# Performance work log

Measured on AMD Instinct MI355X. Metric: run time of the kernel, lower is better.

## Reference

```python
"""Hybrid diffusion / flow-matching backbone: DEPTH layers over latent tokens plus an un-noised context prefix.

Inputs:
  x      (BATCH, SEQ, D_MODEL)     latent tokens on a flattened grid (row = t // GRID_W, col = t % GRID_W)
  c      (BATCH, D_MODEL)          conditioning vector (timestep + pooled condition)
  ctx    (BATCH, CTX_LEN, D_MODEL) context tokens (no grid, no position)
  c_ctx  (D_MODEL,)                learned modulation vector for context tokens
  plus per-layer parameters.
Even layers: multi-head latent attention (A) and differential attention (B) as parallel head groups
(one combined input projection, concatenated heads, one output projection).
Odd layers: grouped-query attention with QK-norm and 2-D axial rotary (C).
Every layer: PEER product-key single-neuron expert FFN.
Each sub-layer: pre-RMSNorm, adaLN shift/scale, gated residual.
Output: latent stream (BATCH, SEQ, D_MODEL).
"""
import math
import jax, jax.numpy as jnp
from jax import lax
import numpy as np

D_MODEL = 2048
BATCH = 2
SEQ = 8192
DEPTH = 4

GRID_W = 64
CTX_LEN = 256
Q_BLOCK = 128
ROPE_BASE = 10000.0
EPS = 1e-6
N_EVEN = (DEPTH + 1) // 2
N_ODD = DEPTH // 2

A_HEADS = 8
A_Q_LORA = 768
A_KV_LORA = 512
A_NOPE = 128
A_ROPE = 64
A_V = 128
A_QK = A_NOPE + A_ROPE

B_HEADS = 8
B_DIM = 64
B_V = 2 * B_DIM

AB_SIZES = (A_Q_LORA, A_KV_LORA, A_ROPE, B_HEADS * 2 * B_DIM, B_HEADS * 2 * B_DIM, B_HEADS * B_V)
AB_IN = sum(AB_SIZES)
AB_OUT = A_HEADS * A_V + B_HEADS * B_V

C_HEADS = 16
C_KV_HEADS = 4
C_GROUP = C_HEADS // C_KV_HEADS
C_DIM = 128
C_IN = (C_HEADS + 2 * C_KV_HEADS) * C_DIM
C_OUT = C_HEADS * C_DIM

P_HEADS = 8
N_KEYS = 128
N_EXPERTS = N_KEYS * N_KEYS
P_DQ = 256
P_TOPK = 16
P_CHUNK = 128


def rmsnorm(x, g):
    xf = x.astype(jnp.float32)
    y = xf * lax.rsqrt(jnp.mean(xf * xf, axis=-1, keepdims=True) + EPS)
    return (y * g.astype(jnp.float32)).astype(x.dtype)


def modulate(h, shift, scale):
    return h * (1 + scale) + shift


def axial_angles(rows, rot_dim):
    n_freq = rot_dim // 4
    freqs = ROPE_BASE ** (-jnp.arange(n_freq, dtype=jnp.float32) / n_freq)
    row = jnp.broadcast_to(jnp.arange(rows, dtype=jnp.float32)[:, None], (rows, GRID_W)).reshape(-1)
    col = jnp.broadcast_to(jnp.arange(GRID_W, dtype=jnp.float32)[None, :], (rows, GRID_W)).reshape(-1)
    return row[:, None] * freqs, col[:, None] * freqs


def rope_half(x, ang):
    half = x.shape[-1] // 2
    a = ang.reshape((ang.shape[0],) + (1,) * (x.ndim - 3) + (ang.shape[-1],))
    cos = jnp.cos(a).astype(x.dtype)
    sin = jnp.sin(a).astype(x.dtype)
    x1, x2 = x[..., :half], x[..., half:]
    return jnp.concatenate([x1 * cos - x2 * sin, x1 * sin + x2 * cos], axis=-1)


def axial_rope(x, ang):
    row_ang, col_ang = ang
    half = x.shape[-1] // 2
    return jnp.concatenate([rope_half(x[..., :half], row_ang), rope_half(x[..., half:], col_ang)], axis=-1)


def sweep_query_blocks(fn, q):
    b, s = q.shape[:2]
    nb = s // Q_BLOCK
    blocks = jnp.moveaxis(q.reshape((b, nb, Q_BLOCK) + q.shape[2:]), 1, 0)
    out = lax.map(fn, blocks)
    return jnp.moveaxis(out, 0, 1).reshape((b, s) + out.shape[3:])


def attend(q, k, v, scale):
    s = jnp.einsum('bqhgd,bkhd->bhgqk', q, k).astype(jnp.float32) * scale
    p = jax.nn.softmax(s, axis=-1).astype(v.dtype)
    return jnp.einsum('bhgqk,bkhd->bqhgd', p, v)


def diff_attend(q, k, v, lam, scale):
    s = jnp.einsum('bqhmd,bkhmd->bhmqk', q, k).astype(jnp.float32) * scale
    p = jax.nn.softmax(s, axis=-1)
    w = (p[:, :, 0] - lam * p[:, :, 1]).astype(v.dtype)
    return jnp.einsum('bhqk,bkhd->bqhd', w, v)


def mixer_ab(h, hz, w_in, g_cq, w_uq, g_ckv, w_ukv, g_qn_a, g_kn_a, lam_vec, g_qn_b, g_kn_b, g_sub,
             w_out, ang_a, ang_b, lam_init, ctx_out):
    split_at = [int(i) for i in np.cumsum(AB_SIZES)[:-1]]

    def project(u):
        bsz, n = u.shape[:2]
        c_q, c_kv, k_rope, bq, bk, bv = jnp.split(u @ w_in, split_at, axis=-1)
        qa = rmsnorm((rmsnorm(c_q, g_cq) @ w_uq).reshape(bsz, n, A_HEADS, A_QK), g_qn_a)
        kv = (rmsnorm(c_kv, g_ckv) @ w_ukv).reshape(bsz, n, A_HEADS, A_NOPE + A_V)
        k_rope = jnp.broadcast_to(k_rope[:, :, None, :], (bsz, n, A_HEADS, A_ROPE))
        ka = rmsnorm(jnp.concatenate([kv[..., :A_NOPE], k_rope], axis=-1), g_kn_a)
        va = kv[..., A_NOPE:]
        qb = rmsnorm(bq.reshape(bsz, n, B_HEADS, 2, B_DIM), g_qn_b)
        kb = rmsnorm(bk.reshape(bsz, n, B_HEADS, 2, B_DIM), g_kn_b)
        vb = bv.reshape(bsz, n, B_HEADS, B_V)
        return qa, ka, va, qb, kb, vb

    def rope_mla(t):
        return jnp.concatenate([t[..., :A_NOPE], axial_rope(t[..., A_NOPE:], ang_a)], axis=-1)

    qa, ka, va, qb, kb, vb = project(h)
    qaz, kaz, vaz, qbz, kbz, vbz = project(hz)
    qa, ka = rope_mla(qa), rope_mla(ka)
    qb, kb = axial_rope(qb, ang_b), axial_rope(kb, ang_b)
    ka_all = jnp.concatenate([ka, kaz], axis=1)
    va_all = jnp.concatenate([va, vaz], axis=1)
    kb_all = jnp.concatenate([kb, kbz], axis=1)
    vb_all = jnp.concatenate([vb, vbz], axis=1)
    lv = lam_vec.astype(jnp.float32)
    lam = jnp.exp(jnp.sum(lv[0] * lv[1])) - jnp.exp(jnp.sum(lv[2] * lv[3])) + lam_init
    sa = A_QK ** -0.5
    sb = B_DIM ** -0.5

    def merge(oa, ob):
        bsz, n = oa.shape[:2]
        ob = rmsnorm(ob, g_sub) * (1.0 - lam_init)
        return jnp.concatenate([oa.reshape(bsz, n, -1), ob.reshape(bsz, n, -1)], axis=-1) @ w_out

    oa = sweep_query_blocks(lambda q: attend(q[:, :, :, None], ka_all, va_all, sa)[:, :, :, 0], qa)
    ob = sweep_query_blocks(lambda q: diff_attend(q, kb_all, vb_all, lam, sb), qb)
    out_x = merge(oa, ob)
    out_z = None
    if ctx_out:
        out_z = merge(attend(qaz[:, :, :, None], kaz, vaz, sa)[:, :, :, 0],
                      diff_attend(qbz, kbz, vbz, lam, sb))
    return out_x, out_z


def mixer_c(h, hz, w_in, g_qn, g_kn, w_out, ang, ctx_out):
    def project(u):
        bsz, n = u.shape[:2]
        p = u @ w_in
        q = p[..., :C_HEADS * C_DIM].reshape(bsz, n, C_KV_HEADS, C_GROUP, C_DIM)
        k = p[..., C_HEADS * C_DIM:(C_HEADS + C_KV_HEADS) * C_DIM].reshape(bsz, n, C_KV_HEADS, C_DIM)
        v = p[..., (C_HEADS + C_KV_HEADS) * C_DIM:].reshape(bsz, n, C_KV_HEADS, C_DIM)
        return rmsnorm(q, g_qn), rmsnorm(k, g_kn), v

    q, k, v = project(h)
    qz, kz, vz = project(hz)
    q, k = axial_rope(q, ang), axial_rope(k, ang)
    k_all = jnp.concatenate([k, kz], axis=1)
    v_all = jnp.concatenate([v, vz], axis=1)
    scale = C_DIM ** -0.5
    bsz, n = h.shape[:2]
    o = sweep_query_blocks(lambda qb: attend(qb, k_all, v_all, scale), q)
    out_x = o.reshape(bsz, n, C_OUT) @ w_out
    out_z = None
    if ctx_out:
        out_z = attend(qz, kz, vz, scale).reshape(bsz, hz.shape[1], C_OUT) @ w_out
    return out_x, out_z


def peer(h, w_pq, sub_keys, expert_u, expert_v):
    bsz, n, d = h.shape
    tokens = h.reshape(-1, P_CHUNK, d)

    def chunk(hc):
        q = (hc @ w_pq).reshape(P_CHUNK, P_HEADS, 2, P_DQ // 2)
        s = jnp.einsum('chpd,hpnd->chpn', q, sub_keys).astype(jnp.float32)
        s_top, i_top = lax.top_k(s, P_TOPK)
        cand = (s_top[:, :, 0, :, None] + s_top[:, :, 1, None, :]).reshape(P_CHUNK, P_HEADS, P_TOPK * P_TOPK)
        cand_idx = (i_top[:, :, 0, :, None] * N_KEYS + i_top[:, :, 1, None, :]).reshape(P_CHUNK, P_HEADS, P_TOPK * P_TOPK)
        best, pos = lax.top_k(cand, P_TOPK)
        idx = jnp.take_along_axis(cand_idx, pos, axis=-1)
        g = jax.nn.softmax(best, axis=-1)
        u = jnp.take(expert_u, idx, axis=0)
        a = jnp.einsum('cd,chkd->chk', hc, u).astype(jnp.float32)
        w = (g * jax.nn.gelu(a)).astype(h.dtype)
        vsel = jnp.take(expert_v, idx, axis=0)
        return jnp.einsum('chk,chkd->cd', w, vsel)

    return lax.map(chunk, tokens).reshape(bsz, n, d)


def setup_inputs(seed: int = 0) -> dict:
    key = jax.random.key(seed)
    ks = iter(jax.random.split(key, 40))
    f32 = jnp.float32

    def nrm(shape, scale):
        return jax.random.normal(next(ks), shape, f32) * scale

    def gain(shape):
        return 1.0 + 0.02 * jax.random.normal(next(ks), shape, f32)

    D = D_MODEL
    return {
        "x": nrm((BATCH, SEQ, D), 1.0),
        "c": nrm((BATCH, D), 1.0),
        "ctx": nrm((BATCH, CTX_LEN, D), 1.0),
        "c_ctx": nrm((D,), 1.0),
        "w_mod": nrm((DEPTH, D, 6 * D), 0.5 * D ** -0.5),
        "b_mod": nrm((DEPTH, 6 * D), 0.02),
        "g_norm1": gain((DEPTH, D)),
        "g_norm2": gain((DEPTH, D)),
        "w_in_ab": nrm((N_EVEN, D, AB_IN), D ** -0.5),
        "g_cq": gain((N_EVEN, A_Q_LORA)),
        "w_uq": nrm((N_EVEN, A_Q_LORA, A_HEADS * A_QK), A_Q_LORA ** -0.5),
        "g_ckv": gain((N_EVEN, A_KV_LORA)),
        "w_ukv": nrm((N_EVEN, A_KV_LORA, A_HEADS * (A_NOPE + A_V)), A_KV_LORA ** -0.5),
        "g_qn_a": gain((N_EVEN, A_QK)),
        "g_kn_a": gain((N_EVEN, A_QK)),
        "lam_vec": nrm((N_EVEN, 4, B_DIM), 0.1),
        "g_qn_b": gain((N_EVEN, B_DIM)),
        "g_kn_b": gain((N_EVEN, B_DIM)),
        "g_sub_b": gain((N_EVEN, B_V)),
        "w_out_ab": nrm((N_EVEN, AB_OUT, D), AB_OUT ** -0.5),
        "w_in_c": nrm((N_ODD, D, C_IN), D ** -0.5),
        "g_qn_c": gain((N_ODD, C_DIM)),
        "g_kn_c": gain((N_ODD, C_DIM)),
        "w_out_c": nrm((N_ODD, C_OUT, D), C_OUT ** -0.5),
        "w_pq": nrm((DEPTH, D, P_HEADS * P_DQ), D ** -0.5),
        "sub_keys": nrm((DEPTH, P_HEADS, 2, N_KEYS, P_DQ // 2), (P_DQ // 2) ** -0.5),
        "expert_u": nrm((DEPTH, N_EXPERTS, D), D ** -0.5),
        "expert_v": nrm((DEPTH, N_EXPERTS, D), (P_HEADS * P_TOPK) ** -0.5),
    }


def reference(x, c, ctx, c_ctx, w_mod, b_mod, g_norm1, g_norm2, w_in_ab, g_cq, w_uq, g_ckv, w_ukv,
              g_qn_a, g_kn_a, lam_vec, g_qn_b, g_kn_b, g_sub_b, w_out_ab, w_in_c, g_qn_c, g_kn_c,
              w_out_c, w_pq, sub_keys, expert_u, expert_v):
    seq = x.shape[1]
    rows = seq // GRID_W
    ang_a = axial_angles(rows, A_ROPE)
    ang_b = axial_angles(rows, B_DIM)
    ang_c = axial_angles(rows, C_DIM)
    z = ctx
    sc = jax.nn.silu(c)
    sz = jax.nn.silu(c_ctx)
    for layer in range(DEPTH):
        last = layer == DEPTH - 1
        e = layer // 2
        mod_x = (sc @ w_mod[layer] + b_mod[layer])[:, None, :]
        mod_z = sz @ w_mod[layer] + b_mod[layer]
        sh1, sc1, gt1, sh2, sc2, gt2 = jnp.split(mod_x, 6, axis=-1)
        zsh1, zsc1, zgt1, zsh2, zsc2, zgt2 = jnp.split(mod_z, 6, axis=-1)

        h = modulate(rmsnorm(x, g_norm1[layer]), sh1, sc1)
        hz = modulate(rmsnorm(z, g_norm1[layer]), zsh1, zsc1)
        if layer % 2 == 0:
            lam_init = 0.8 - 0.6 * math.exp(-0.3 * layer)
            out_x, out_z = mixer_ab(h, hz, w_in_ab[e], g_cq[e], w_uq[e], g_ckv[e], w_ukv[e],
                                    g_qn_a[e], g_kn_a[e], lam_vec[e], g_qn_b[e], g_kn_b[e],
                                    g_sub_b[e], w_out_ab[e], ang_a, ang_b, lam_init, not last)
        else:
            out_x, out_z = mixer_c(h, hz, w_in_c[e], g_qn_c[e], g_kn_c[e], w_out_c[e], ang_c, not last)
        x = x + gt1 * out_x
        x = x + gt2 * peer(modulate(rmsnorm(x, g_norm2[layer]), sh2, sc2),
                           w_pq[layer], sub_keys[layer], expert_u[layer], expert_v[layer])
        if not last:
            z = z + zgt1 * out_z
            z = z + zgt2 * peer(modulate(rmsnorm(z, g_norm2[layer]), zsh2, zsc2),
                                w_pq[layer], sub_keys[layer], expert_u[layer], expert_v[layer])
    return x
```

## Files before the change

### kernel.hip

```cpp
#include <hip/hip_runtime.h>
#include <stdint.h>
#include <stdio.h>

#ifndef MK_PER_PHASE_LAUNCH
#define MK_PER_PHASE_LAUNCH 0
#endif

#ifndef MLA_QL
#define MLA_QL 0
#endif
#ifndef GQA_QL
#define GQA_QL 0
#endif
#ifndef QKT_GRP
#define QKT_GRP 12
#endif
#ifndef EB
#define EB 4
#endif
#ifndef MLA_SD
#define MLA_SD 1
#endif
#ifndef GQA_SD
#define GQA_SD 2
#endif
#ifndef ATT_SEL
#define ATT_SEL 3
#endif
#ifndef PH_DOUBLE
#define PH_DOUBLE 0u
#endif
#ifndef PH_MASK
#define PH_MASK 0xFFFFFFFFu
#endif
#define LAS __attribute__((address_space(3)))
typedef unsigned short bf16_t;
typedef short bf16x8 __attribute__((ext_vector_type(8)));
typedef short s16x4 __attribute__((ext_vector_type(4)));
typedef float f32x4 __attribute__((ext_vector_type(4)));
typedef float f32x2 __attribute__((ext_vector_type(2)));
typedef float f32x16 __attribute__((ext_vector_type(16)));
typedef unsigned u32x4 __attribute__((ext_vector_type(4)));
typedef unsigned u32x2 __attribute__((ext_vector_type(2)));
typedef __bf16 bf16x2_t __attribute__((ext_vector_type(2)));

constexpr int DM = 2048, NB = 2, SEQ = 8192, DEPTH = 4, CTXL = 256;
constexpr int TL = NB * SEQ;
constexpr int TZ = NB * CTXL;
constexpr int TT = TL + TZ;
constexpr int KPB = SEQ + CTXL;
constexpr int AB_IN = 4416, AB_INP = 4608;
constexpr int C_IN = 3072;
constexpr int NEXP = 16384;
constexpr float EPS = 1e-6f;
constexpr float LOG2E = 1.4426950408889634f;

constexpr size_t al256(size_t x) { return (x + 255) / 256 * 256; }
constexpr size_t WS_CTL = 0, CTL_BYTES = 1u << 20;
constexpr size_t WS_MOD = WS_CTL + CTL_BYTES;
constexpr size_t WS_TAB16 = WS_MOD + al256((size_t)4 * 3 * 12288 * 4);
constexpr size_t WS_TAB32 = WS_TAB16 + al256((size_t)128 * 16 * 2 * 4);
constexpr size_t WS_LAM = WS_TAB32 + al256((size_t)128 * 32 * 2 * 4);
constexpr size_t WS_WINAB = WS_LAM + 256;
constexpr size_t WS_WUQ = WS_WINAB + (size_t)2 * AB_INP * DM * 2;
constexpr size_t WS_WUKV = WS_WUQ + (size_t)2 * 1536 * 768 * 2;
constexpr size_t WS_WOUTAB = WS_WUKV + (size_t)2 * 2048 * 512 * 2;
constexpr size_t WS_WINC = WS_WOUTAB + (size_t)2 * DM * DM * 2;
constexpr size_t WS_WOUTC = WS_WINC + (size_t)2 * C_IN * DM * 2;
constexpr size_t WS_WPQ = WS_WOUTC + (size_t)2 * DM * DM * 2;
constexpr size_t WS_SUBK = WS_WPQ + (size_t)4 * DM * DM * 2;
constexpr size_t WS_EU = WS_SUBK + (size_t)4 * 8 * 2 * 128 * 128 * 2;
constexpr int EROW = DM * 6 / 8;
constexpr size_t WS_EV = WS_EU + (size_t)4 * NEXP * DM;
constexpr size_t WS_SU = WS_EV + (size_t)4 * NEXP * DM;
constexpr size_t WS_SV = WS_SU + (size_t)4 * NEXP * 4;
constexpr size_t WS_X = WS_SV + (size_t)4 * NEXP * 4;
constexpr size_t WS_H = WS_X + (size_t)TT * DM * 4;
constexpr size_t WS_P1 = WS_H + (size_t)TT * DM * 2;
constexpr size_t WS_QA = WS_P1 + (size_t)TT * AB_INP * 2;
constexpr size_t WS_KV = WS_QA + (size_t)TT * 1536 * 2;
constexpr size_t WS_Q1 = WS_KV + (size_t)TT * 2048 * 2;
constexpr size_t WS_K1 = WS_Q1 + (size_t)TT * 2048 * 2;
constexpr size_t WS_V1 = WS_K1 + (size_t)TT * 1536 * 2;
constexpr size_t WS_Q2 = WS_V1 + (size_t)TT * 1024 * 2;
constexpr size_t WS_K2 = WS_Q2 + (size_t)TT * 1024 * 2;
constexpr size_t WS_V2 = WS_K2 + (size_t)TT * 1024 * 2;
constexpr size_t WS_OF = WS_V2 + (size_t)TT * 1024 * 2;
constexpr size_t WS_AO = WS_OF + (size_t)TT * 3072 * 4;
constexpr size_t WS_PQ = WS_AO + (size_t)TT * DM * 2;
constexpr size_t WS_PIDX = WS_PQ + (size_t)TT * DM * 2;
constexpr size_t WS_PG = WS_PIDX + (size_t)TT * 128 * 4;
constexpr size_t WS_END = WS_PG + (size_t)TT * 128 * 4;

constexpr int LDS_MAIN = 157696;
constexpr int LDS_MISC = LDS_MAIN;
constexpr int LDS_BYTES = LDS_MAIN + 4096;

__device__ __forceinline__ unsigned cvt_pk_bf16(float lo, float hi) { unsigned r; asm("v_cvt_pk_bf16_f32 %0, %1, %2" : "=v"(r) : "v"(lo), "v"(hi)); return r; }
__device__ __forceinline__ float bf_lo(unsigned w) { return __uint_as_float(w << 16); }
__device__ __forceinline__ float bf_hi(unsigned w) { return __uint_as_float(w & 0xffff0000u); }
template <int M> __device__ __forceinline__ float swz_xor(float v) { return __int_as_float(__builtin_amdgcn_ds_swizzle(__float_as_int(v), (M << 10) | 0x1f)); }
__device__ __forceinline__ float xor32_partner(float v, int lane) {
    const auto rr = __builtin_amdgcn_permlane32_swap(__float_as_uint(v), __float_as_uint(v), false, false);
    return __uint_as_float(lane < 32 ? rr[1] : rr[0]);
}
__device__ __forceinline__ float hw_sum(float v) {
    v += swz_xor<16>(v); v += swz_xor<8>(v); v += swz_xor<4>(v); v += swz_xor<2>(v); v += swz_xor<1>(v);
    return v;
}
__device__ __forceinline__ float wave_sum(float v) {
    v = hw_sum(v);
    const auto rr = __builtin_amdgcn_permlane32_swap(__float_as_uint(v), __float_as_uint(v), false, false);
    return __uint_as_float(rr[0]) + __uint_as_float(rr[1]);
}
__device__ __forceinline__ float wave_max(float v) {
    v = fmaxf(v, swz_xor<16>(v)); v = fmaxf(v, swz_xor<8>(v)); v = fmaxf(v, swz_xor<4>(v)); v = fmaxf(v, swz_xor<2>(v)); v = fmaxf(v, swz_xor<1>(v));
    const auto rr = __builtin_amdgcn_permlane32_swap(__float_as_uint(v), __float_as_uint(v), false, false);
    return fmaxf(__uint_as_float(rr[0]), __uint_as_float(rr[1]));
}
__device__ __forceinline__ int mbcnt64(unsigned long long m) { return (int)__builtin_amdgcn_mbcnt_hi((unsigned)(m >> 32), __builtin_amdgcn_mbcnt_lo((unsigned)m, 0u)); }
__device__ __forceinline__ int fresh_lane() { int l; asm volatile("v_mbcnt_lo_u32_b32 %0, -1, 0\n\tv_mbcnt_hi_u32_b32 %0, -1, %0" : "=v"(l)); return l; }
__device__ __forceinline__ int krow_of(int t) { return t < TL ? (t >> 13) * KPB + (t & (SEQ - 1)) : ((t - TL) >> 8) * KPB + SEQ + ((t - TL) & (CTXL - 1)); }
__device__ __forceinline__ int vsel_of_row(int t) { return t < SEQ ? 0 : (t < TL ? 1 : 2); }

#define XB_TMO      128
#define XB_XCNT(j)  (256  + 64 * (j))
#define XB_XSUB(j)  (1280 + 64 * (j))
#define XB_XGEN(j)  (2304 + 64 * (j))
#define XB_TOP      3328
#define XB_TOPGEN   3392
#define XCD_BAR_WORDS 3456
#define XB_SPIN_CAP (1u << 27)
__device__ __forceinline__ unsigned xb_ld(unsigned* p)              { return __hip_atomic_load(p, __ATOMIC_RELAXED, __HIP_MEMORY_SCOPE_AGENT); }
__device__ __forceinline__ unsigned xb_add(unsigned* p, unsigned v) { return __hip_atomic_fetch_add(p, v, __ATOMIC_RELAXED, __HIP_MEMORY_SCOPE_AGENT); }
__device__ __forceinline__ unsigned xb_xcc_id() { return (unsigned)__builtin_amdgcn_s_getreg((3 << 11) | 20) & 0xFu; }
#define XB_SPIN(cond, bar) do { unsigned _sp = 0; while (cond) { __builtin_amdgcn_s_sleep(1); \
    if ((++_sp & 255u) == 0u) { if (xb_ld(&(bar)[XB_TMO])) break; if (_sp > XB_SPIN_CAP) { atomicAdd(&(bar)[XB_TMO], 1u); break; } } } } while (0)
struct XcdBarrier { unsigned* bar; unsigned x; volatile LAS unsigned* st; };
__device__ __forceinline__ XcdBarrier xcd_barrier_post(unsigned* bar, volatile LAS unsigned* st) {
    XcdBarrier b; b.bar = bar; b.x = xb_xcc_id(); b.st = st;
    if (threadIdx.x == 0) (void)xb_add(&bar[XB_XCNT(b.x)], 1u);
    return b;
}
__device__ __forceinline__ void xcd_barrier_complete(unsigned* bar, unsigned x, unsigned& nloc, unsigned& nx) {
    asm volatile("" : "+s"(x));
    const unsigned G = gridDim.x * gridDim.y * gridDim.z;
    unsigned sum, cnt, mine, sp = 0u;
    for (;;) {
        sum = 0u; cnt = 0u; mine = 0u;
#pragma unroll
        for (unsigned j = 0; j < 16; ++j) { const unsigned c = xb_ld(&bar[XB_XCNT(j)]); sum += c; cnt += (c > 0u) ? 1u : 0u; mine = (j == x) ? c : mine; }
        if (sum == G) break;
        __builtin_amdgcn_s_sleep(1);
        if ((++sp & 255u) == 0u) { if (xb_ld(&bar[XB_TMO])) break; if (sp > XB_SPIN_CAP) { atomicAdd(&bar[XB_TMO], 1u); break; } }
    }
    nloc = mine > 0u ? mine : 1u; nx = cnt > 0u ? cnt : 1u;
}
__device__ __forceinline__ void xcd_barrier(const XcdBarrier& b, const bool thread0  ) {
    asm volatile("s_waitcnt vmcnt(0)" ::: "memory");
    __syncthreads();
    if (thread0) {
        unsigned* bar = b.bar;
        __builtin_amdgcn_s_waitcnt(0);
        unsigned nloc = b.st[0], nx = b.st[1];
        if (nloc == 0u) { xcd_barrier_complete(bar, b.x, nloc, nx); b.st[0] = nloc; b.st[1] = nx; }
        const unsigned old = xb_add(&bar[XB_XSUB(b.x)], 1u);
        const unsigned gen = old / nloc;
        if (old + 1u == (gen + 1u) * nloc) {
            __builtin_amdgcn_fence(__ATOMIC_RELEASE, "agent");
            asm volatile("s_waitcnt vmcnt(0)" ::: "memory");
            const unsigned og = xb_add(&bar[XB_TOP], 1u);
            const unsigned tg = og / nx;
            if (og + 1u == (tg + 1u) * nx) xb_add(&bar[XB_TOPGEN], 1u);
            else XB_SPIN(xb_ld(&bar[XB_TOPGEN]) == tg, bar);
            __builtin_amdgcn_fence(__ATOMIC_ACQUIRE, "agent");
            xb_add(&bar[XB_XGEN(b.x)], 1u);
            asm volatile("s_waitcnt vmcnt(0)" ::: "memory");
        } else {
            XB_SPIN(xb_ld(&bar[XB_XGEN(b.x)]) == gen, bar);
            __builtin_amdgcn_fence(__ATOMIC_ACQUIRE, "agent");
            asm volatile("s_waitcnt vmcnt(0)" ::: "memory");
        }
    }
    __syncthreads();
}

namespace pg8 {
constexpr int BM = 256, BK = 64, HALF = 128, HTB = HALF * BK * 2, STAGE_BYTES = 8 * HTB, NXCD = 8, WGM = 8;
__host__ __device__ __forceinline__ int lds_byte(int r, int c) { const int st = (r >> 4) * 2 + (c >> 5), rr = r & 15, cc = c & 31, ob = rr * 64 + cc * 2; return st * 1024 + (ob ^ (((ob >> 9) & 1) << 5)); }
__host__ __device__ __forceinline__ void stage_rc(int b, int& R, int& C) { const int st = b / 1024, sb = b % 1024, swz = sb ^ (((sb >> 9) & 1) << 5); R = (st >> 1) * 16 + swz / 64; C = (st & 1) * 32 + (swz % 64) / 2; }
__host__ __device__ __forceinline__ int perm32(int rho) { const int n = rho >> 4, i = rho & 15; return 8 * (i >> 2) + 4 * n + (i & 3); }
struct Unit { int pm, pn; };
struct Gemm { const bf16_t* A; const bf16_t* Bt; int M, N, K, lda; };
struct StaticOrder {
    int nM, nN, nwg, G, c;
    __host__ __device__ void init(int M, int N, int G_, int c_) { nM = M / BM; nN = N / BM; nwg = nM * nN; G = G_; c = c_; }
    __host__ __device__ bool next(int i, Unit& u) const {
        const long L = (long)i * G + c; if (L >= nwg) return false;
        int wgid = (int)L; { const int q = nwg / NXCD, r = nwg % NXCD, xcd = wgid % NXCD, off = wgid / NXCD; wgid = (xcd < r ? xcd * (q + 1) : r * (q + 1) + (xcd - r) * q) + off; }
        const int nig = WGM * nN, gid = wgid / nig, fm = gid * WGM, gsz = (nM - fm) < WGM ? (nM - fm) : WGM;
        u.pm = fm + ((wgid % nig) % gsz); u.pn = (wgid % nig) / gsz; return true;
    }
    __device__ __forceinline__ void a_ready(const Unit&) const {}
    __device__ __forceinline__ void done(const Unit&) const {}
};
struct EpiBf16 {
    static constexpr bool PERM = true;
    bf16_t* O; int ldc;
    __device__ __forceinline__ void operator()(const f32x4 (&acc)[2][2][4][2], const Unit& u, int wr, int wc, int fr, int fq) const {
        const int row0 = u.pm * BM + wr * 64 + fr; const int col0 = u.pn * BM + wc * 32 + 8 * fq;
#pragma unroll
        for (int ai = 0; ai < 2; ++ai)
#pragma unroll
            for (int m = 0; m < 4; ++m) { bf16_t* rowp = O + (size_t)(row0 + ai * HALF + m * 16) * ldc + col0;
#pragma unroll
                for (int bj = 0; bj < 2; ++bj) { const f32x4 v0 = acc[ai][bj][m][0], v1 = acc[ai][bj][m][1];
                    u32x4 w; w.x = cvt_pk_bf16(v0[0], v0[1]); w.y = cvt_pk_bf16(v0[2], v0[3]); w.z = cvt_pk_bf16(v1[0], v1[1]); w.w = cvt_pk_bf16(v1[2], v1[3]);
                    *(u32x4*)(rowp + bj * HALF) = w; } }
    }
};
struct EpiResid {
    static constexpr bool PERM = false;
    float* X; const float* modl; int chunk;
    __device__ __forceinline__ void operator()(const f32x4 (&acc)[2][2][4][2], const Unit& u, int wr, int wc, int fr, int fq) const {
        const int row0 = u.pm * BM + wr * 64 + fr, col0 = u.pn * BM + wc * 32 + 4 * fq;
        const int vs = u.pm < 32 ? 0 : (u.pm < 64 ? 1 : 2);
        const float* gate = modl + (size_t)vs * 12288 + chunk * 2048 + col0;
        f32x4 gv[2][2];
#pragma unroll
        for (int bj = 0; bj < 2; ++bj)
#pragma unroll
            for (int n = 0; n < 2; ++n) gv[bj][n] = *(const f32x4*)(gate + bj * HALF + n * 16);
#pragma unroll
        for (int ai = 0; ai < 2; ++ai)
#pragma unroll
            for (int m = 0; m < 4; ++m) { float* rowp = X + (size_t)(row0 + ai * HALF + m * 16) * DM + col0;
#pragma unroll
                for (int bj = 0; bj < 2; ++bj)
#pragma unroll
                    for (int n = 0; n < 2; ++n) { float* p = rowp + bj * HALF + n * 16; const f32x4 xo = *(const f32x4*)p; *(f32x4*)p = xo + gv[bj][n] * acc[ai][bj][m][n]; } }
    }
};

template <class Epi, class Sched>
__device__ __forceinline__ void gemm_phase(LAS unsigned char* lds, const Gemm g, const Sched& S, const Epi& E, int tid_in) {
    const int tid_l = tid_in * 64 + fresh_lane();
    const int tid = tid_l, wid = tid_in  , lane = tid & 63, wr = wid >> 2, wc = wid & 3, fr = lane & 15, fq = lane >> 4;
    const int K = g.K, nt = K / BK, lda = g.lda;
    unsigned voffA[2], voffB[2];
#pragma unroll
    for (int i = 0; i < 2; ++i) { int R, C; stage_rc(tid * 16 + i * 8192, R, C); const int Rb = Epi::PERM ? ((R & ~31) + perm32(R & 31)) : R;
        voffA[i] = (unsigned)(R * lda + C) * 2u; voffB[i] = (unsigned)(Rb * K + C) * 2u; }
    const size_t kstep = (size_t)(BK * 2);
    const size_t hstepA = (size_t)HALF * lda * 2, hstepB = (size_t)HALF * K * 2;
    const size_t tstepA = 2 * hstepA, tstepB = 2 * hstepB;
    const unsigned ldsw = (unsigned)wid * 1024u;
    const int aoff = lds_byte(wr * 64 + fr, fq * 8), boff = lds_byte(wc * 32 + fr, fq * 8);
#define PG8_SA(b, h) (((b) * 2 + (h)) * HTB)
#define PG8_SB(b, h) ((4 + (b) * 2 + (h)) * HTB)
#define PG8_STAGE(bufoff, gbase, voff) do { _Pragma("unroll") for (int _i = 0; _i < 2; ++_i) \
        __builtin_amdgcn_global_load_lds((const unsigned*)((const char*)(gbase) + (voff)[_i]), (LAS unsigned*)(lds + (bufoff) + ldsw + _i * 8192), 16, 0, 0); } while (0)
#define PG8_LDA(dst, b, h) do { _Pragma("unroll") for (int m = 0; m < 4; ++m) _Pragma("unroll") for (int k = 0; k < 2; ++k) dst[m][k] = *(const LAS bf16x8*)(lds + PG8_SA(b, h) + aoff + m * 2048 + k * 1024); } while (0)
#define PG8_LDB(dst, b, h) do { _Pragma("unroll") for (int n = 0; n < 2; ++n) _Pragma("unroll") for (int k = 0; k < 2; ++k) dst[n][k] = *(const LAS bf16x8*)(lds + PG8_SB(b, h) + boff + n * 2048 + k * 1024); } while (0)
#define PG8_MMA(ai, bj, At, Bt) do { __builtin_amdgcn_s_setprio(1); _Pragma("unroll") for (int m = 0; m < 4; ++m) _Pragma("unroll") for (int n = 0; n < 2; ++n) _Pragma("unroll") for (int k = 0; k < 2; ++k) \
        acc[ai][bj][m][n] = __builtin_amdgcn_mfma_f32_16x16x32_bf16(Bt[n][k], At[m][k], acc[ai][bj][m][n], 0, 0, 0); __builtin_amdgcn_s_setprio(0); } while (0)
#define PG8_WAIT_V(n) asm volatile("s_waitcnt vmcnt(" #n ")" ::: "memory")
#define PG8_WAIT_L(n) asm volatile("s_waitcnt lgkmcnt(" #n ")" ::: "memory")
#define PG8_BAR __builtin_amdgcn_s_barrier()
#define PG8_SCHED __builtin_amdgcn_sched_barrier(0)
    Unit cur, nxt; int ui = 0;
    if (!S.next(0, cur)) return;
    f32x4 acc[2][2][4][2];
#pragma unroll
    for (int a = 0; a < 2; ++a)
#pragma unroll
        for (int b = 0; b < 2; ++b)
#pragma unroll
            for (int m = 0; m < 4; ++m)
#pragma unroll
                for (int n = 0; n < 2; ++n) acc[a][b][m][n] = (f32x4){0.f, 0.f, 0.f, 0.f};
    bf16x8 At[4][2], B0[2][2], B1[2][2];
    const char* cA = (const char*)g.A + (size_t)cur.pm * tstepA; const char* cB = (const char*)g.Bt + (size_t)cur.pn * tstepB;
    S.a_ready(cur);
    PG8_STAGE(PG8_SB(0, 0), cB, voffB); PG8_STAGE(PG8_SA(0, 0), cA, voffA); PG8_STAGE(PG8_SB(0, 1), cB + hstepB, voffB); PG8_STAGE(PG8_SA(0, 1), cA + hstepA, voffA);
    if (wr == 1) PG8_BAR;
    PG8_WAIT_V(4); PG8_BAR;
    PG8_STAGE(PG8_SB(1, 0), cB + kstep, voffB); PG8_STAGE(PG8_SA(1, 0), cA + kstep, voffA); PG8_STAGE(PG8_SB(1, 1), cB + hstepB + kstep, voffB);
    PG8_WAIT_V(6); PG8_BAR;
    for (;;) {
        const bool has_next = S.next(ui + 1, nxt);
        const char* nA = has_next ? (const char*)g.A + (size_t)nxt.pm * tstepA : cA; const char* nB = has_next ? (const char*)g.Bt + (size_t)nxt.pn * tstepB : cB;
        for (int t = 0; t < nt; t += 2) {
            const bool last = (t == nt - 2);
            const char* a1 = cA + (size_t)(t + 1) * kstep;
            const char* a2 = last ? nA : cA + (size_t)(t + 2) * kstep; const char* b2 = last ? nB : cB + (size_t)(t + 2) * kstep;
            const char* a3 = a2 + kstep; const char* b3 = b2 + kstep;
            if (last && has_next) S.a_ready(nxt);
            PG8_LDB(B0, 0, 0); PG8_SCHED; PG8_LDA(At, 0, 0); PG8_STAGE(PG8_SA(1, 1), a1 + hstepA, voffA);
            PG8_WAIT_L(8); PG8_BAR; PG8_WAIT_L(0); PG8_MMA(0, 0, At, B0); PG8_BAR; PG8_SCHED;
            PG8_LDB(B1, 0, 1); PG8_STAGE(PG8_SB(0, 0), b2, voffB);
            PG8_BAR; PG8_WAIT_L(0); PG8_MMA(0, 1, At, B1); PG8_BAR;
            PG8_LDA(At, 0, 1); PG8_STAGE(PG8_SA(0, 0), a2, voffA);
            PG8_BAR; PG8_WAIT_L(0); PG8_MMA(1, 0, At, B0); PG8_BAR; PG8_SCHED;
            PG8_STAGE(PG8_SB(0, 1), b2 + hstepB, voffB);
            PG8_WAIT_V(6); PG8_BAR; PG8_MMA(1, 1, At, B1); PG8_BAR;
            PG8_LDB(B0, 1, 0); PG8_SCHED; PG8_LDA(At, 1, 0); PG8_STAGE(PG8_SA(0, 1), a2 + hstepA, voffA);
            PG8_WAIT_L(8); PG8_BAR; PG8_WAIT_L(0); PG8_MMA(0, 0, At, B0); PG8_BAR; PG8_SCHED;
            PG8_LDB(B1, 1, 1); PG8_STAGE(PG8_SB(1, 0), b3, voffB);
            PG8_BAR; PG8_WAIT_L(0); PG8_MMA(0, 1, At, B1); PG8_BAR;
            PG8_LDA(At, 1, 1); PG8_STAGE(PG8_SA(1, 0), a3, voffA);
            PG8_BAR; PG8_WAIT_L(0); PG8_MMA(1, 0, At, B0); PG8_BAR; PG8_SCHED;
            PG8_STAGE(PG8_SB(1, 1), b3 + hstepB, voffB);
            PG8_WAIT_V(6); PG8_BAR; PG8_MMA(1, 1, At, B1); PG8_BAR;
        }
        E(acc, cur, wr, wc, fr, fq); S.done(cur);
        if (!has_next) break;
#pragma unroll
        for (int a = 0; a < 2; ++a)
#pragma unroll
            for (int b = 0; b < 2; ++b)
#pragma unroll
                for (int m = 0; m < 4; ++m)
#pragma unroll
                    for (int n = 0; n < 2; ++n) acc[a][b][m][n] = (f32x4){0.f, 0.f, 0.f, 0.f};
        cur = nxt; cA = nA; cB = nB; ++ui;
    }
    PG8_WAIT_V(0);
    if (wr == 0) PG8_BAR;
    PG8_BAR;
#undef PG8_SA
#undef PG8_SB
#undef PG8_STAGE
#undef PG8_LDA
#undef PG8_LDB
#undef PG8_MMA
#undef PG8_WAIT_V
#undef PG8_WAIT_L
#undef PG8_BAR
#undef PG8_SCHED
}
}

namespace att {
constexpr int NW = 8, QBLK = 32, KVBLK = 64, DV = 128;
constexpr float THR = 8.f;
constexpr int SHM_V = KVBLK * DV * 2;
#define SBAR() __builtin_amdgcn_sched_barrier(0)
__device__ __forceinline__ int crow(int r, int hi) { return (r & 3) + 8 * (r >> 2) + 4 * hi; }
__device__ __forceinline__ unsigned cvtpk(float lo, float hi) { unsigned r; asm volatile("v_cvt_pk_bf16_f32 %0, %1, %2" : "=v"(r) : "v"(lo), "v"(hi)); return r; }
__device__ __forceinline__ void partialSM(f32x16& p0, f32x16& p1, float& m_reg, float& mn, float& alpha, const float C, const float thr_raw) {
    float pmax = p0[0];
#pragma unroll
    for (int r = 1; r < 16; ++r) pmax = fmaxf(pmax, p0[r]);
#pragma unroll
    for (int r = 0; r < 16; ++r) pmax = fmaxf(pmax, p1[r]);
    { auto rr = __builtin_amdgcn_permlane32_swap(__float_as_uint(pmax), __float_as_uint(pmax), false, false);
      pmax = fmaxf(__uint_as_float(rr[0]), __uint_as_float(rr[1])); }
    if (__builtin_expect(__all(pmax - m_reg <= thr_raw), 1)) { mn = m_reg; alpha = 1.f; }
    else { mn = fmaxf(m_reg, pmax); alpha = __builtin_amdgcn_exp2f((m_reg - mn) * C); m_reg = mn; }
    const float mnC = -mn * C;
#pragma unroll
    for (int r = 0; r < 16; ++r) p0[r] = fmaf(p0[r], C, mnC);
#pragma unroll
    for (int r = 0; r < 16; ++r) p1[r] = fmaf(p1[r], C, mnC);
#pragma unroll
    for (int r = 0; r < 16; ++r) p0[r] = __builtin_amdgcn_exp2f(p0[r]);
}
__device__ __forceinline__ void finishSM(f32x16& p0, f32x16& p1, float alpha, float& l_reg, bf16x8& pa0, bf16x8& pa1, bf16x8& pa2, bf16x8& pa3) {
#pragma unroll
    for (int r = 0; r < 16; ++r) p1[r] = __builtin_amdgcn_exp2f(p1[r]);
    float ps = 0;
#pragma unroll
    for (int r = 0; r < 16; ++r) ps += p0[r];
#pragma unroll
    for (int r = 0; r < 16; ++r) ps += p1[r];
    { auto rr = __builtin_amdgcn_permlane32_swap(__float_as_uint(ps), __float_as_uint(ps), false, false);
      ps = __uint_as_float(rr[0]) + __uint_as_float(rr[1]); }
    l_reg = l_reg * alpha + ps;
#define PK4(P, BASE, OUT) do { unsigned a0 = cvtpk(P[BASE + 0], P[BASE + 1]), a1 = cvtpk(P[BASE + 2], P[BASE + 3]);   \
    unsigned b0 = cvtpk(P[BASE + 4], P[BASE + 5]), b1 = cvtpk(P[BASE + 6], P[BASE + 7]);                              \
    auto r0 = __builtin_amdgcn_permlane32_swap(a0, b0, false, false); auto r1 = __builtin_amdgcn_permlane32_swap(a1, b1, false, false); \
    u32x4 w = {r0[0], r1[0], r0[1], r1[1]}; OUT = *reinterpret_cast<bf16x8*>(&w); } while (0)
    PK4(p0, 0, pa0); PK4(p0, 8, pa1); PK4(p1, 0, pa2); PK4(p1, 8, pa3);
#undef PK4
}
template <int DQK, int QL>
__device__ __forceinline__ void qkt(f32x16& p0, f32x16& p1, const char* Ks, const bf16x8 (&qr)[DQK / 16 - QL], const char* qpark, int r32, int hi) {
    constexpr int RS = DQK * 2 + 16, NQR = DQK / 16 - QL, GRP = (DQK > 128) ? QKT_GRP : DQK / 16;
    p0 = f32x16{}; p1 = f32x16{};
#pragma unroll
    for (int g0 = 0; g0 < DQK / 16; g0 += GRP) {
#pragma unroll
        for (int d0 = g0; d0 < g0 + GRP; ++d0) { const int cb = (d0 * 16 + hi * 8) * 2;
            const bf16x8 b0 = *reinterpret_cast<const bf16x8*>(Ks + r32 * RS + cb);
            const bf16x8 b1 = *reinterpret_cast<const bf16x8*>(Ks + (32 + r32) * RS + cb);
            bf16x8 qf; if (d0 < NQR) qf = qr[d0 < NQR ? d0 : 0]; else qf = *reinterpret_cast<const bf16x8*>(qpark + (d0 - NQR) * 1024);
            p0 = __builtin_amdgcn_mfma_f32_32x32x16_bf16(b0, qf, p0, 0, 0, 0);
            p1 = __builtin_amdgcn_mfma_f32_32x32x16_bf16(b1, qf, p1, 0, 0, 0); }
        if (g0 + GRP < DQK / 16) SBAR();
    }
}
__device__ __forceinline__ int v_st(int k, int c) { const int kk = (k & ~0xC) | ((k & 4) << 1) | ((k & 8) >> 1); return ((kk >> 3) * 4 + (c >> 5)) * 512 + ((kk & 7) * 32 + (c & 31)) * 2; }
__device__ __forceinline__ int v_rd_base(int lane) { return ((lane & 3) << 3) | (((lane >> 2) & 3) << 6) | (((lane >> 4) & 1) << 5) | (((lane >> 5) & 1) << 8); }
constexpr int v_rd_off(int d0, int ks, int half) { return d0 * 512 + ks * 4096 + half * 2048; }
template <int OFF> __device__ __forceinline__ s16x4 tr_read(int vb) {
    s16x4 r; asm volatile("ds_read_b64_tr_b16 %0, %1 offset:%2" : "=&v"(r) : "v"(vb), "i"(OFF) : "memory"); return r;
}
template <int D0> __device__ __forceinline__ void pv_one(f32x16& od, int vb, bf16x8 pa0, bf16x8 pa1, bf16x8 pa2, bf16x8 pa3) {
    const s16x4 l0 = tr_read<v_rd_off(D0, 0, 0)>(vb), h0 = tr_read<v_rd_off(D0, 0, 1)>(vb), l1 = tr_read<v_rd_off(D0, 1, 0)>(vb), h1 = tr_read<v_rd_off(D0, 1, 1)>(vb);
    const s16x4 l2 = tr_read<v_rd_off(D0, 2, 0)>(vb), h2 = tr_read<v_rd_off(D0, 2, 1)>(vb), l3 = tr_read<v_rd_off(D0, 3, 0)>(vb), h3 = tr_read<v_rd_off(D0, 3, 1)>(vb);
    asm volatile("s_waitcnt lgkmcnt(0)" ::: "memory"); SBAR();
#define PK(L, H) (bf16x8){L[0], L[1], L[2], L[3], H[0], H[1], H[2], H[3]}
    od = __builtin_amdgcn_mfma_f32_32x32x16_bf16(pa0, PK(l0, h0), od, 0, 0, 0);
    od = __builtin_amdgcn_mfma_f32_32x32x16_bf16(pa1, PK(l1, h1), od, 0, 0, 0);
    od = __builtin_amdgcn_mfma_f32_32x32x16_bf16(pa2, PK(l2, h2), od, 0, 0, 0);
    od = __builtin_amdgcn_mfma_f32_32x32x16_bf16(pa3, PK(l3, h3), od, 0, 0, 0);
#undef PK
}
__device__ __forceinline__ void pv_d0(f32x16* o, int vb, bf16x8 pa0, bf16x8 pa1, bf16x8 pa2, bf16x8 pa3) {
    pv_one<0>(o[0], vb, pa0, pa1, pa2, pa3); pv_one<1>(o[1], vb, pa0, pa1, pa2, pa3); pv_one<2>(o[2], vb, pa0, pa1, pa2, pa3); pv_one<3>(o[3], vb, pa0, pa1, pa2, pa3);
}
template <int DQK> struct ScaleOf { static constexpr float scale = DQK == 192 ? 0.07216878364870322f : (DQK == 128 ? 0.08838834764831845f : 0.125f); };
template <int DQK, int SDEPTH, int QL, int ldq, int ldk, int ldv, int ldo>
__device__ __forceinline__ void attn_body(const bf16_t* __restrict__ Qb, const bf16_t* __restrict__ Kh, const bf16_t* __restrict__ Vh,
                                          bf16_t* __restrict__ Ob, int seq, char* lds, int tid_in) {
    constexpr float C = ScaleOf<DQK>::scale * 1.4426950408889634f, thr_raw = THR / ScaleOf<DQK>::scale;
    constexpr int RS = DQK * 2 + 16  , SHM_K = KVBLK * RS, NKP = DQK / 64, KPR = DQK / 8;
    const int tid_l = tid_in * 64 + fresh_lane();
    const int tid = tid_l, wid = tid_in  , lane = tid & 63, r32 = lane & 31, hi = lane >> 5;
    char* V_lds = lds; char* K_lds = lds + 2 * SHM_V;
    float* ws = (float*)(lds + 2 * SHM_V + 2 * SHM_K) + wid * 64; float* li_l = ws; float* al_l = ws + 32;
    constexpr int NQR = DQK / 16 - QL;
    char* qpark = lds + 2 * SHM_V + 2 * SHM_K + 2048 + wid * (QL * 1024) + lane * 16;
    float m_reg = -1e30f, l_reg = 0; f32x16 o[4] = {}; bf16x8 qr[NQR];
    const bf16_t* Qw = Qb + (size_t)(wid * QBLK + r32) * ldq + hi * 8;
#pragma unroll
    for (int d0 = 0; d0 < NQR; ++d0) qr[d0] = *reinterpret_cast<const bf16x8*>(Qw + d0 * 16);
#pragma unroll
    for (int d0 = 0; d0 < QL; ++d0) *(bf16x8*)(qpark + d0 * 1024) = *reinterpret_cast<const bf16x8*>(Qw + (NQR + d0) * 16);
    const int sr = tid >> 4, sc = (tid & 15) * 8, vst0 = v_st(sr, sc), vst1 = v_st(32 + sr, sc);
    int koff[NKP], klds[NKP];
#pragma unroll
    for (int i = 0; i < NKP; ++i) { const int row = tid >> 3, c8 = (tid & 7) + 8 * i; koff[i] = row * ldk + c8 * 8; klds[i] = row * RS + c8 * 16; }
    const int vb0 = (int)(uintptr_t)V_lds + v_rd_base(lane);
    bf16x8 sv0[SDEPTH], sv1[SDEPTH], sk[SDEPTH][NKP];
#define SLOAD(i, k0) do { sv0[i] = *reinterpret_cast<const bf16x8*>(&Vh[(size_t)((k0) + sr) * ldv + sc]); sv1[i] = *reinterpret_cast<const bf16x8*>(&Vh[(size_t)((k0) + 32 + sr) * ldv + sc]); \
    _Pragma("unroll") for (int _q = 0; _q < NKP; ++_q) sk[i][_q] = *reinterpret_cast<const bf16x8*>(&Kh[(size_t)(k0) * ldk + koff[_q]]); } while (0)
#define SWRITE(b, i) do { *(bf16x8*)(V_lds + (b) * SHM_V + vst0) = sv0[i]; *(bf16x8*)(V_lds + (b) * SHM_V + vst1) = sv1[i]; \
    _Pragma("unroll") for (int _q = 0; _q < NKP; ++_q) *(bf16x8*)(K_lds + (b) * SHM_K + klds[_q]) = sk[i][_q]; } while (0)
#define SWAIT() do { if constexpr (SDEPTH == 2) { if constexpr (NKP == 1) asm volatile("s_waitcnt vmcnt(3)" ::: "memory"); else if constexpr (NKP == 2) asm volatile("s_waitcnt vmcnt(4)" ::: "memory"); else asm volatile("s_waitcnt vmcnt(5)" ::: "memory"); } \
    else asm volatile("s_waitcnt vmcnt(0)" ::: "memory"); } while (0)
#define RESC(a) do { if (__any((a) < 1.f)) { if (hi == 0) al_l[r32] = (a); asm volatile("s_waitcnt lgkmcnt(0)" ::: "memory"); \
    _Pragma("unroll") for (int d = 0; d < 4; ++d) _Pragma("unroll") for (int r = 0; r < 16; ++r) o[d][r] *= al_l[crow(r, hi)]; } } while (0)
    f32x16 pA0, pA1, pB0, pB1; float mnA, mnB, alA, alB; bf16x8 pa0, pa1, pa2, pa3; const int NT = seq / KVBLK;
    constexpr int SE = 0, SO = SDEPTH - 1;
    SLOAD(SE, 0); asm volatile("s_waitcnt vmcnt(0)" ::: "memory"); SWRITE(0, SE); __syncthreads();
    qkt<DQK, QL>(pA0, pA1, K_lds, qr, qpark, r32, hi); partialSM(pA0, pA1, m_reg, mnA, alA, C, thr_raw);
    SLOAD(SO, KVBLK); if constexpr (SDEPTH == 2) { if (2 < NT) SLOAD(SE, 2 * KVBLK); }
    SWAIT(); SWRITE(1, SO); __syncthreads();
    for (int j = 1; j + 1 < NT; j += 2) {
        SBAR(); qkt<DQK, QL>(pB0, pB1, K_lds + SHM_K, qr, qpark, r32, hi);
        finishSM(pA0, pA1, alA, l_reg, pa0, pa1, pa2, pa3); SBAR();
        SLOAD(SO, (j + SDEPTH) * KVBLK); SBAR();
        pv_d0(o, vb0, pa0, pa1, pa2, pa3); partialSM(pB0, pB1, m_reg, mnB, alB, C, thr_raw);
        __syncthreads(); SWAIT(); SWRITE(0, SE);
        RESC(alB); __syncthreads();
        SBAR(); qkt<DQK, QL>(pA0, pA1, K_lds, qr, qpark, r32, hi);
        finishSM(pB0, pB1, alB, l_reg, pa0, pa1, pa2, pa3); SBAR();
        if (SDEPTH == 1 || j + 3 < NT) SLOAD(SE, (j + 1 + SDEPTH) * KVBLK); SBAR();
        pv_d0(o, vb0 + SHM_V, pa0, pa1, pa2, pa3); partialSM(pA0, pA1, m_reg, mnA, alA, C, thr_raw);
        __syncthreads(); SWAIT(); SWRITE(1, SO);
        RESC(alA); __syncthreads();
    }
    SBAR(); qkt<DQK, QL>(pB0, pB1, K_lds + SHM_K, qr, qpark, r32, hi);
    finishSM(pA0, pA1, alA, l_reg, pa0, pa1, pa2, pa3); SBAR();
    pv_d0(o, vb0, pa0, pa1, pa2, pa3); partialSM(pB0, pB1, m_reg, mnB, alB, C, thr_raw);
    __syncthreads(); RESC(alB);
    finishSM(pB0, pB1, alB, l_reg, pa0, pa1, pa2, pa3); SBAR();
    pv_d0(o, vb0 + SHM_V, pa0, pa1, pa2, pa3);
    if (hi == 0) li_l[r32] = l_reg; asm volatile("s_waitcnt lgkmcnt(0)" ::: "memory");
    float rli[16];
#pragma unroll
    for (int r = 0; r < 16; ++r) rli[r] = __builtin_amdgcn_rcpf(li_l[crow(r, hi)]);
    bf16_t* Ow = Ob + (size_t)(wid * QBLK) * ldo + (r32 & ~1);
    const bool odd = (r32 & 1) != 0;
#pragma unroll
    for (int r = 0; r < 16; r += 2) { const int orow = crow(r, hi) + (odd ? 1 : 0);
#pragma unroll
        for (int d0 = 0; d0 < 4; ++d0) { const float a = o[d0][r] * rli[r], b = o[d0][r + 1] * rli[r + 1];
            const float recv = swz_xor<1>(odd ? a : b);
            const unsigned w = odd ? cvtpk(recv, b) : cvtpk(a, recv);
            *(unsigned*)(Ow + (size_t)orow * ldo + d0 * 32) = w; } }
    __syncthreads();
#undef SLOAD
#undef SWRITE
#undef SWAIT
#undef RESC
}
template <int DQK, int QL, int ldq, int ldk, int ldv, int ldo>
__device__ __forceinline__ void attn_body_simple(const bf16_t* __restrict__ Qb, const bf16_t* __restrict__ Kh, const bf16_t* __restrict__ Vh,
                                                 bf16_t* __restrict__ Ob, int seq, char* lds, int tid_in) {
    constexpr float C = ScaleOf<DQK>::scale * 1.4426950408889634f, thr_raw = THR / ScaleOf<DQK>::scale;
    constexpr int RS = DQK * 2 + 16  , SHM_K = KVBLK * RS, NKP = DQK / 64, KPR = DQK / 8;
    const int tid_l = tid_in * 64 + fresh_lane();
    const int tid = tid_l, wid = tid_in  , lane = tid & 63, r32 = lane & 31, hi = lane >> 5;
    char* V_lds = lds; char* K_lds = lds + 2 * SHM_V;
    float* ws = (float*)(lds + 2 * SHM_V + 2 * SHM_K) + wid * 64; float* li_l = ws; float* al_l = ws + 32;
    constexpr int NQR = DQK / 16 - QL;
    char* qpark = lds + 2 * SHM_V + 2 * SHM_K + 2048 + wid * (QL * 1024) + lane * 16;
    float m_reg = -1e30f, l_reg = 0; f32x16 o[4] = {}; bf16x8 qr[NQR];
    const bf16_t* Qw = Qb + (size_t)(wid * QBLK + r32) * ldq + hi * 8;
#pragma unroll
    for (int d0 = 0; d0 < NQR; ++d0) qr[d0] = *reinterpret_cast<const bf16x8*>(Qw + d0 * 16);
#pragma unroll
    for (int d0 = 0; d0 < QL; ++d0) *(bf16x8*)(qpark + d0 * 1024) = *reinterpret_cast<const bf16x8*>(Qw + (NQR + d0) * 16);
    const int sr = tid >> 4, sc = (tid & 15) * 8, vst0 = v_st(sr, sc), vst1 = v_st(32 + sr, sc);
    int koff[NKP], klds[NKP];
#pragma unroll
    for (int i = 0; i < NKP; ++i) { const int row = tid >> 3, c8 = (tid & 7) + 8 * i; koff[i] = row * ldk + c8 * 8; klds[i] = row * RS + c8 * 16; }
    const int vb0 = (int)(uintptr_t)V_lds + v_rd_base(lane);
    bf16x8 sv0, sv1, sk[NKP];
#define SLOAD(k0) do { sv0 = *reinterpret_cast<const bf16x8*>(&Vh[(size_t)((k0) + sr) * ldv + sc]); sv1 = *reinterpret_cast<const bf16x8*>(&Vh[(size_t)((k0) + 32 + sr) * ldv + sc]); \
    _Pragma("unroll") for (int _q = 0; _q < NKP; ++_q) sk[_q] = *reinterpret_cast<const bf16x8*>(&Kh[(size_t)(k0) * ldk + koff[_q]]); } while (0)
#define SWRITE(b) do { *(bf16x8*)(V_lds + (b) * SHM_V + vst0) = sv0; *(bf16x8*)(V_lds + (b) * SHM_V + vst1) = sv1; \
    _Pragma("unroll") for (int _q = 0; _q < NKP; ++_q) *(bf16x8*)(K_lds + (b) * SHM_K + klds[_q]) = sk[_q]; } while (0)
#define RESC(a) do { if (__any((a) < 1.f)) { if (hi == 0) al_l[r32] = (a); asm volatile("s_waitcnt lgkmcnt(0)" ::: "memory"); \
    _Pragma("unroll") for (int d = 0; d < 4; ++d) _Pragma("unroll") for (int r = 0; r < 16; ++r) o[d][r] *= al_l[crow(r, hi)]; } } while (0)
    const int NT = seq / KVBLK;
    SLOAD(0); asm volatile("s_waitcnt vmcnt(0)" ::: "memory"); SWRITE(0); __syncthreads();
    for (int j = 0; j < NT; ++j) {
        const int b = j & 1;
        if (j + 1 < NT) SLOAD((j + 1) * KVBLK);
        SBAR();
        f32x16 p0, p1; float mn, al; bf16x8 pa0, pa1, pa2, pa3;
        { const char* Ks = K_lds + b * SHM_K; p0 = f32x16{}; p1 = f32x16{};
#pragma unroll
          for (int d0 = 0; d0 < DQK / 16; ++d0) { const int cb = (d0 * 16 + hi * 8) * 2;
              const bf16x8 b0 = *reinterpret_cast<const bf16x8*>(Ks + r32 * RS + cb);
              const bf16x8 b1 = *reinterpret_cast<const bf16x8*>(Ks + (32 + r32) * RS + cb);
              bf16x8 qf; if (d0 < NQR) qf = qr[d0 < NQR ? d0 : 0]; else qf = *(const bf16x8*)(qpark + (d0 - NQR) * 1024);
              p0 = __builtin_amdgcn_mfma_f32_32x32x16_bf16(b0, qf, p0, 0, 0, 0);
              p1 = __builtin_amdgcn_mfma_f32_32x32x16_bf16(b1, qf, p1, 0, 0, 0); } }
        partialSM(p0, p1, m_reg, mn, al, C, thr_raw);
        RESC(al);
        finishSM(p0, p1, al, l_reg, pa0, pa1, pa2, pa3); SBAR();
        pv_d0(o, vb0 + b * SHM_V, pa0, pa1, pa2, pa3);
        if (j + 1 < NT) { asm volatile("s_waitcnt vmcnt(0)" ::: "memory"); SWRITE(b ^ 1); }
        __syncthreads();
    }
    if (hi == 0) li_l[r32] = l_reg; asm volatile("s_waitcnt lgkmcnt(0)" ::: "memory");
    float rli[16];
#pragma unroll
    for (int r = 0; r < 16; ++r) rli[r] = __builtin_amdgcn_rcpf(li_l[crow(r, hi)]);
    bf16_t* Ow = Ob + (size_t)(wid * QBLK) * ldo + (r32 & ~1);
    const bool odd = (r32 & 1) != 0;
#pragma unroll
    for (int r = 0; r < 16; r += 2) { const int orow = crow(r, hi) + (odd ? 1 : 0);
#pragma unroll
        for (int d0 = 0; d0 < 4; ++d0) { const float a = o[d0][r] * rli[r], b = o[d0][r + 1] * rli[r + 1];
            const float recv = swz_xor<1>(odd ? a : b);
            const unsigned w = odd ? cvtpk(recv, b) : cvtpk(a, recv);
            *(unsigned*)(Ow + (size_t)orow * ldo + d0 * 32) = w; } }
    __syncthreads();
#undef SLOAD
#undef SWRITE
#undef RESC
}
}

struct Params {
    const float* x; const float* c; const float* ctx; const float* c_ctx; const float* w_mod; const float* b_mod; const float* g_norm1; const float* g_norm2;
    const float* w_in_ab; const float* g_cq; const float* w_uq; const float* g_ckv; const float* w_ukv; const float* g_qn_a; const float* g_kn_a; const float* lam_vec;
    const float* g_qn_b; const float* g_kn_b; const float* g_sub_b; const float* w_out_ab; const float* w_in_c; const float* g_qn_c; const float* g_kn_c; const float* w_out_c;
    const float* w_pq; const float* sub_keys; const float* expert_u; const float* expert_v;
    float* out; unsigned char* ws; int ph_lo, ph_hi;
};

typedef const __attribute__((address_space(4))) Params CParams;
struct Ctx {
    int tid, lane, wid, G, vcu, bx;
    unsigned char* ws; char* lds;
};

__device__ __forceinline__ void tconv(const Ctx& F, const float* src, bf16_t* dst, const float* gain, int nmat, int K, int N, int Npad) {
    float* tile = (float*)(F.lds + 32768);
    const int ntn = Npad / 64, ntk = K / 64, per = ntn * ntk, total = per * nmat;
    for (int it = F.vcu; it < total; it += F.G) {
        const int mat = it / per, rem = it % per, tn = rem / ntk, tk = rem % ntk, k0 = tk * 64, n0 = tn * 64;
        const float* s = src + (size_t)mat * K * N; bf16_t* d = dst + (size_t)mat * Npad * K;
        __syncthreads();
        { const int r = F.tid >> 4, c4 = (F.tid & 15) * 4;
#pragma unroll
          for (int i = 0; i < 2; ++i) { const int rr = r + i * 32; f32x4 v = (f32x4){0.f, 0.f, 0.f, 0.f};
              if (n0 + c4 < N) v = *(const f32x4*)(s + (size_t)(k0 + rr) * N + n0 + c4);
              tile[rr * 65 + c4 + 0] = v[0]; tile[rr * 65 + c4 + 1] = v[1]; tile[rr * 65 + c4 + 2] = v[2]; tile[rr * 65 + c4 + 3] = v[3]; } }
        __syncthreads();
        { const int n = F.tid >> 3, kc = (F.tid & 7) * 8; float v[8];
#pragma unroll
          for (int e = 0; e < 8; ++e) { v[e] = tile[(kc + e) * 65 + n]; if (gain) v[e] *= gain[(size_t)mat * K + k0 + kc + e]; }
          u32x4 w; w.x = cvt_pk_bf16(v[0], v[1]); w.y = cvt_pk_bf16(v[2], v[3]); w.z = cvt_pk_bf16(v[4], v[5]); w.w = cvt_pk_bf16(v[6], v[7]);
          *(u32x4*)(d + (size_t)(n0 + n) * K + k0 + kc) = w; }
    }
}
__device__ __forceinline__ void cvt_flat(const Ctx& F, const float* src, bf16_t* dst, size_t n8) {
    for (size_t i = (size_t)F.vcu * 512 + F.tid; i < n8; i += (size_t)F.G * 512) {
        const f32x4 a = *(const f32x4*)(src + i * 8), b = *(const f32x4*)(src + i * 8 + 4);
        u32x4 w; w.x = cvt_pk_bf16(a[0], a[1]); w.y = cvt_pk_bf16(a[2], a[3]); w.z = cvt_pk_bf16(b[0], b[1]); w.w = cvt_pk_bf16(b[2], b[3]);
        *(u32x4*)(dst + i * 8) = w;
    }
}
typedef unsigned v6u __attribute__((ext_vector_type(6)));
typedef float v32f __attribute__((ext_vector_type(32)));
typedef float v16f __attribute__((ext_vector_type(16)));
__device__ __forceinline__ float fp6_val(int c) { return c < 8 ? c * 0.125f : (c < 16 ? 1.f + (c - 8) * 0.125f : (c < 24 ? 2.f + (c - 16) * 0.25f : 4.f + (c - 24) * 0.5f)); }
__device__ __forceinline__ int fp6_code(float x) { return x < 1.f ? (int)(x * 8.f + 0.5f) : (x < 2.f ? 8 + (int)((x - 1.f) * 8.f + 0.5f) : (x < 4.f ? 16 + (int)((x - 2.f) * 4.f + 0.5f) : 24 + (int)((x - 4.f) * 2.f + 0.5f))); }
__device__ __forceinline__ void cvt_rows_fp6(const Ctx& F, const float* src, unsigned char* dst, float* descale, int R) {
    float* stg = (float*)(F.lds + 65536) + F.wid * (64 * 33);
    int* permL = (int*)(F.lds + 65536 + 8 * 64 * 33 * 4) + F.wid * 32;
    float fac;
    {   v16f lo, hi;
#pragma unroll
        for (int i = 0; i < 16; ++i) { lo[i] = fp6_val(i); hi[i] = fp6_val(16 + i); }
        const v6u w = __builtin_amdgcn_cvt_scalef32_2xpk16_fp6_f32(lo, hi, 1.0f);
        const v32f f = __builtin_amdgcn_cvt_scalef32_pk32_f32_fp6(w, 1.0f);
        float mx = 0.f;
#pragma unroll
        for (int j = 0; j < 32; ++j) mx = fmaxf(mx, f[j]);
        fac = mx * (1.f / 7.5f);
        const float inv = fac > 0.f ? 1.f / fac : 1.f;
        if (F.lane == 0) {
#pragma unroll
            for (int j = 0; j < 32; ++j) permL[j] = fp6_code(f[j] * inv) & 31; }
        asm volatile("s_waitcnt lgkmcnt(0)" ::: "memory"); __builtin_amdgcn_wave_barrier(); asm volatile("" ::: "memory");
    }
    for (int row = F.vcu * 8 + F.wid; row < R; row += F.G * 8) {
        const float* s = src + (size_t)row * DM + F.lane * 32; f32x4 v[8]; float am = 0.f;
#pragma unroll
        for (int i = 0; i < 8; ++i) { v[i] = *(const f32x4*)(s + i * 4);
#pragma unroll
            for (int e = 0; e < 4; ++e) am = fmaxf(am, fabsf(v[i][e])); }
        am = wave_max(am);
        const float sc = am > 0.f ? 7.f / am : 1.f;
#pragma unroll
        for (int i = 0; i < 8; ++i)
#pragma unroll
            for (int e = 0; e < 4; ++e) stg[F.lane * 33 + permL[i * 4 + e]] = v[i][e] * sc;
        asm volatile("s_waitcnt lgkmcnt(0)" ::: "memory"); __builtin_amdgcn_wave_barrier(); asm volatile("" ::: "memory");
        v16f lo, hi;
#pragma unroll
        for (int i = 0; i < 16; ++i) { lo[i] = stg[F.lane * 33 + i]; hi[i] = stg[F.lane * 33 + 16 + i]; }
        asm volatile("s_waitcnt lgkmcnt(0)" ::: "memory"); __builtin_amdgcn_wave_barrier(); asm volatile("" ::: "memory");
        const v6u w = __builtin_amdgcn_cvt_scalef32_2xpk16_fp6_f32(lo, hi, 1.0f);
        u32x2* d = (u32x2*)(dst + (size_t)row * EROW + F.lane * 24);
        d[0] = (u32x2){w[0], w[1]}; d[1] = (u32x2){w[2], w[3]}; d[2] = (u32x2){w[4], w[5]};
        if (F.lane == 0) descale[row] = (am > 0.f ? am * (1.f / 7.f) : 1.f) / (fac > 0.f ? fac : 1.f);
    }
}
__device__ __forceinline__ float silu_f(float v) { return v / (1.f + __expf(-v)); }

__device__ __forceinline__ void prologue_phase(const Ctx& F, CParams& P) {
    unsigned char* ws = F.ws;
    {
        float* sv = (float*)F.lds;
        float* part = (float*)(F.lds + 24576);
        for (int i = F.tid; i < 3 * DM; i += 512) { const int v = i / DM, k = i % DM; const float cv = v < 2 ? P.c[v * DM + k] : P.c_ctx[k]; sv[i] = silu_f(cv); }
        __syncthreads();
        float* mod = (float*)(ws + WS_MOD);
        for (int it = F.vcu; it < DEPTH * 192; it += F.G) {
            const int l = it / 192, n0 = (it % 192) * 64;
            const float* wp = P.w_mod + ((size_t)l * DM + F.wid * 256) * 12288 + n0 + F.lane;
            float a0 = 0.f, a1 = 0.f, a2 = 0.f;
#pragma unroll 8
            for (int k = 0; k < 256; ++k) { const float w = wp[(size_t)k * 12288]; const int kk = F.wid * 256 + k; a0 += sv[kk] * w; a1 += sv[DM + kk] * w; a2 += sv[2 * DM + kk] * w; }
            part[(F.wid * 3 + 0) * 64 + F.lane] = a0; part[(F.wid * 3 + 1) * 64 + F.lane] = a1; part[(F.wid * 3 + 2) * 64 + F.lane] = a2;
            __syncthreads();
            if (F.wid < 3) { float s = 0.f;
#pragma unroll
                for (int w = 0; w < 8; ++w) s += part[(w * 3 + F.wid) * 64 + F.lane];
                mod[((size_t)l * 3 + F.wid) * 12288 + n0 + F.lane] = s + P.b_mod[(size_t)l * 12288 + n0 + F.lane]; }
            __syncthreads();
        }
    }
    if (F.vcu == 0) {
        float* t16 = (float*)(ws + WS_TAB16); float* t32 = (float*)(ws + WS_TAB32);
        for (int i = F.tid; i < 128 * 16; i += 512) { const int pos = i >> 4, f = i & 15; const float fr = powf(10000.f, -(float)f / 16.f); const float a = (float)pos * fr; float s, c; sincosf(a, &s, &c); t16[i * 2] = c; t16[i * 2 + 1] = s; }
        for (int i = F.tid; i < 128 * 32; i += 512) { const int pos = i >> 5, f = i & 31; const float fr = powf(10000.f, -(float)f / 32.f); const float a = (float)pos * fr; float s, c; sincosf(a, &s, &c); t32[i * 2] = c; t32[i * 2 + 1] = s; }
        if (F.wid < 2) { const float* lv = P.lam_vec + F.wid * 256; const float d1 = wave_sum(lv[F.lane] * lv[64 + F.lane]), d2 = wave_sum(lv[128 + F.lane] * lv[192 + F.lane]);
            const float lam_init = 0.8f - 0.6f * expf(-0.3f * (float)(2 * F.wid));
            if (F.lane == 0) ((float*)(ws + WS_LAM))[F.wid] = expf(d1) - expf(d2) + lam_init; }
    }
    tconv(F, P.w_in_ab, (bf16_t*)(ws + WS_WINAB), nullptr, 2, DM, AB_IN, AB_INP);
    tconv(F, P.w_uq, (bf16_t*)(ws + WS_WUQ), P.g_cq, 2, 768, 1536, 1536);
    tconv(F, P.w_ukv, (bf16_t*)(ws + WS_WUKV), P.g_ckv, 2, 512, 2048, 2048);
    tconv(F, P.w_out_ab, (bf16_t*)(ws + WS_WOUTAB), nullptr, 2, DM, DM, DM);
    tconv(F, P.w_in_c, (bf16_t*)(ws + WS_WINC), nullptr, 2, DM, C_IN, C_IN);
    tconv(F, P.w_out_c, (bf16_t*)(ws + WS_WOUTC), nullptr, 2, DM, DM, DM);
    tconv(F, P.w_pq, (bf16_t*)(ws + WS_WPQ), nullptr, 4, DM, DM, DM);
    cvt_flat(F, P.sub_keys, (bf16_t*)(ws + WS_SUBK), (size_t)4 * 8 * 2 * 128 * 128 / 8);
    cvt_rows_fp6(F, P.expert_u, ws + WS_EU, (float*)(ws + WS_SU), 4 * NEXP);
    cvt_rows_fp6(F, P.expert_v, ws + WS_EV, (float*)(ws + WS_SV), 4 * NEXP);
}

__device__ __forceinline__ void norm_phase(const Ctx& F, CParams& P, int layer, int which  , int m_rows) {
    float* X = (float*)(F.ws + WS_X); bf16_t* H = (bf16_t*)(F.ws + WS_H);
    const float* mod = (const float*)(F.ws + WS_MOD) + (size_t)layer * 3 * 12288;
    const float* gn = (which ? P.g_norm2 : P.g_norm1) + (size_t)layer * DM;
    const bool from_in = (layer == 0 && which == 0);
    for (int t = F.vcu * 8 + F.wid; t < m_rows; t += F.G * 8) {
        const int vs = vsel_of_row(t);
        const float* src = from_in ? (t < TL ? P.x + (size_t)t * DM : P.ctx + (size_t)(t - TL) * DM) : X + (size_t)t * DM;
        const float* shf = mod + (size_t)vs * 12288 + (which ? 3 : 0) * DM; const float* scl = shf + DM;
        f32x4 v[8]; float ss = 0.f;
#pragma unroll
        for (int j = 0; j < 8; ++j) { v[j] = *(const f32x4*)(src + j * 256 + F.lane * 4); ss += v[j][0] * v[j][0] + v[j][1] * v[j][1] + v[j][2] * v[j][2] + v[j][3] * v[j][3]; }
        ss = wave_sum(ss);
        const float rstd = rsqrtf(ss * (1.f / DM) + EPS);
#pragma unroll
        for (int j = 0; j < 8; ++j) { const int c = j * 256 + F.lane * 4;
            if (from_in) *(f32x4*)(X + (size_t)t * DM + c) = v[j];
            const f32x4 g = *(const f32x4*)(gn + c), sc = *(const f32x4*)(scl + c), sh = *(const f32x4*)(shf + c);
            f32x4 y;
#pragma unroll
            for (int e = 0; e < 4; ++e) y[e] = (v[j][e] * rstd * g[e]) * (1.f + sc[e]) + sh[e];
            u32x2 w; w.x = cvt_pk_bf16(y[0], y[1]); w.y = cvt_pk_bf16(y[2], y[3]);
            *(u32x2*)(H + (size_t)t * DM + c) = w; }
    }
}

__device__ __forceinline__ float grp16_sum(float v) { v += swz_xor<8>(v); v += swz_xor<4>(v); v += swz_xor<2>(v); v += swz_xor<1>(v); return v; }
__device__ __forceinline__ void rope4(float (&x)[4], int q16, int row, int col, const float* t16) {
    const int seg = q16 >> 3, f0 = (q16 & 3) * 4, pos = seg ? col : row; const bool first = (q16 & 7) < 4;
    const f32x4 c0 = *(const f32x4*)(t16 + (pos * 16 + f0) * 2), c1 = *(const f32x4*)(t16 + (pos * 16 + f0) * 2 + 4);
    const float cs[4] = {c0[0], c0[2], c1[0], c1[2]}, sn[4] = {c0[1], c0[3], c1[1], c1[3]};
#pragma unroll
    for (int e = 0; e < 4; ++e) { const float p = swz_xor<4>(x[e]); x[e] = first ? x[e] * cs[e] - p * sn[e] : p * sn[e] + x[e] * cs[e]; }
}
__device__ __forceinline__ void rope8(float (&x)[8], int q16, int row, int col, const float* t32) {
    const int seg = q16 >> 3, f0 = (q16 & 3) * 8, pos = seg ? col : row; const bool first = (q16 & 7) < 4;
    const float* tp = t32 + (pos * 32 + f0) * 2;
#pragma unroll
    for (int q = 0; q < 4; ++q) { const f32x4 c = *(const f32x4*)(tp + q * 4);
#pragma unroll
        for (int s = 0; s < 2; ++s) { const int e = q * 2 + s; const float cs = c[s * 2], sn = c[s * 2 + 1]; const float p = swz_xor<4>(x[e]); x[e] = first ? x[e] * cs - p * sn : p * sn + x[e] * cs; } }
}
__device__ __forceinline__ void ld8bf(const bf16_t* p, float (&x)[8]) { const u32x4 w = *(const u32x4*)p;
#pragma unroll
    for (int q = 0; q < 4; ++q) { x[q * 2] = bf_lo(w[q]); x[q * 2 + 1] = bf_hi(w[q]); } }
__device__ __forceinline__ void ld4bf(const bf16_t* p, float (&x)[4]) { const u32x2 w = *(const u32x2*)p; x[0] = bf_lo(w.x); x[1] = bf_hi(w.x); x[2] = bf_lo(w.y); x[3] = bf_hi(w.y); }
__device__ __forceinline__ void st8bf(bf16_t* p, const float (&x)[8]) { u32x4 w; w.x = cvt_pk_bf16(x[0], x[1]); w.y = cvt_pk_bf16(x[2], x[3]); w.z = cvt_pk_bf16(x[4], x[5]); w.w = cvt_pk_bf16(x[6], x[7]); *(u32x4*)p = w; }
__device__ __forceinline__ void st4bf(bf16_t* p, const float (&x)[4]) { u32x2 w; w.x = cvt_pk_bf16(x[0], x[1]); w.y = cvt_pk_bf16(x[2], x[3]); *(u32x2*)p = w; }

__device__ __forceinline__ void qkv_even_phase(const Ctx& F, CParams& P, int e) {
    const bf16_t* P1 = (const bf16_t*)(F.ws + WS_P1); const bf16_t* QA = (const bf16_t*)(F.ws + WS_QA); const bf16_t* KV = (const bf16_t*)(F.ws + WS_KV);
    bf16_t* Qm = (bf16_t*)(F.ws + WS_Q1); bf16_t* Km = (bf16_t*)(F.ws + WS_K1); bf16_t* Vm = (bf16_t*)(F.ws + WS_V1);
    bf16_t* Qd = (bf16_t*)(F.ws + WS_Q2); bf16_t* Kd = (bf16_t*)(F.ws + WS_K2); bf16_t* Vd = (bf16_t*)(F.ws + WS_V2);
    const float* t16 = (const float*)(F.ws + WS_TAB16);
    const float* gqa = P.g_qn_a + e * 192; const float* gka = P.g_kn_a + e * 192; const float* gqb = P.g_qn_b + e * 64; const float* gkb = P.g_kn_b + e * 64;
    const int q16 = F.lane & 15, grp = F.lane >> 4;
    float gq_n[8], gq_r[4], gk_n[8], gk_r[4], gqd[4], gkd[4];
#pragma unroll
    for (int i = 0; i < 8; ++i) { gq_n[i] = gqa[q16 * 8 + i]; gk_n[i] = gka[q16 * 8 + i]; }
#pragma unroll
    for (int i = 0; i < 4; ++i) { gq_r[i] = gqa[128 + q16 * 4 + i]; gk_r[i] = gka[128 + q16 * 4 + i]; gqd[i] = gqb[q16 * 4 + i]; gkd[i] = gkb[q16 * 4 + i]; }
    for (int t = F.vcu * 8 + F.wid; t < TT; t += F.G * 8) {
        const bool latent = t < TL; const int s = t & (SEQ - 1), row = s >> 6, col = s & 63; const int kr = krow_of(t);
        const bf16_t* p1 = P1 + (size_t)t * AB_INP;
        float ss = 0.f;
#pragma unroll
        for (int j = 0; j < 3; ++j) { float x[4]; ld4bf(p1 + j * 256 + F.lane * 4, x); ss += x[0] * x[0] + x[1] * x[1] + x[2] * x[2] + x[3] * x[3]; }
        ss = wave_sum(ss); const float rstd_q = rsqrtf(ss * (1.f / 768.f) + EPS);
        float s2 = 0.f;
        { float x[8]; ld8bf(p1 + 768 + F.lane * 8, x);
#pragma unroll
          for (int i = 0; i < 8; ++i) s2 += x[i] * x[i]; }
        s2 = wave_sum(s2); const float rstd_kv = rsqrtf(s2 * (1.f / 512.f) + EPS);
        float kro[4]; ld4bf(p1 + 1280 + q16 * 4, kro);
#pragma unroll
        for (int ps = 0; ps < 2; ++ps) { const int h = ps * 4 + grp; const bf16_t* src = QA + (size_t)t * 1536 + h * 192;
            float xn[8], xr[4]; ld8bf(src + q16 * 8, xn); ld4bf(src + 128 + q16 * 4, xr);
            float sq = 0.f;
#pragma unroll
            for (int i = 0; i < 8; ++i) { xn[i] *= rstd_q; sq += xn[i] * xn[i]; }
#pragma unroll
            for (int i = 0; i < 4; ++i) { xr[i] *= rstd_q; sq += xr[i] * xr[i]; }
            sq = grp16_sum(sq); const float r = rsqrtf(sq * (1.f / 192.f) + EPS);
#pragma unroll
            for (int i = 0; i < 8; ++i) xn[i] *= r * gq_n[i];
#pragma unroll
            for (int i = 0; i < 4; ++i) xr[i] *= r * gq_r[i];
            if (latent) rope4(xr, q16, row, col, t16);
            bf16_t* dst = Qm + ((size_t)t * 8 + h) * 192; st8bf(dst + q16 * 8, xn); st4bf(dst + 128 + q16 * 4, xr); }
#pragma unroll
        for (int ps = 0; ps < 2; ++ps) { const int h = ps * 4 + grp; const bf16_t* src = KV + (size_t)t * 2048 + h * 256;
            float xn[8], xr[4], xv[8]; ld8bf(src + q16 * 8, xn); ld8bf(src + 128 + q16 * 8, xv);
            float sq = 0.f;
#pragma unroll
            for (int i = 0; i < 8; ++i) { xn[i] *= rstd_kv; xv[i] *= rstd_kv; sq += xn[i] * xn[i]; }
#pragma unroll
            for (int i = 0; i < 4; ++i) { xr[i] = kro[i]; sq += xr[i] * xr[i]; }
            sq = grp16_sum(sq); const float r = rsqrtf(sq * (1.f / 192.f) + EPS);
#pragma unroll
            for (int i = 0; i < 8; ++i) xn[i] *= r * gk_n[i];
#pragma unroll
            for (int i = 0; i < 4; ++i) xr[i] *= r * gk_r[i];
            if (latent) rope4(xr, q16, row, col, t16);
            bf16_t* dst = Km + ((size_t)kr * 8 + h) * 192; st8bf(dst + q16 * 8, xn); st4bf(dst + 128 + q16 * 4, xr);
            st8bf(Vm + ((size_t)kr * 8 + h) * 128 + q16 * 8, xv); }
#pragma unroll
        for (int ps = 0; ps < 4; ++ps) { const int hm = ps * 4 + grp;
            float x[4]; ld4bf(p1 + 1344 + hm * 64 + q16 * 4, x);
            float sq = grp16_sum(x[0] * x[0] + x[1] * x[1] + x[2] * x[2] + x[3] * x[3]); float r = rsqrtf(sq * (1.f / 64.f) + EPS);
#pragma unroll
            for (int i = 0; i < 4; ++i) x[i] *= r * gqd[i];
            if (latent) rope4(x, q16, row, col, t16);
            st4bf(Qd + ((size_t)t * 16 + hm) * 64 + q16 * 4, x);
            ld4bf(p1 + 2368 + hm * 64 + q16 * 4, x);
            sq = grp16_sum(x[0] * x[0] + x[1] * x[1] + x[2] * x[2] + x[3] * x[3]); r = rsqrtf(sq * (1.f / 64.f) + EPS);
#pragma unroll
            for (int i = 0; i < 4; ++i) x[i] *= r * gkd[i];
            if (latent) rope4(x, q16, row, col, t16);
            st4bf(Kd + ((size_t)kr * 16 + hm) * 64 + q16 * 4, x); }
#pragma unroll
        for (int j = 0; j < 2; ++j) *(u32x4*)(Vd + (size_t)kr * 1024 + j * 512 + F.lane * 8) = *(const u32x4*)(p1 + 3392 + j * 512 + F.lane * 8);
    }
}
__device__ __forceinline__ void qkv_odd_phase(const Ctx& F, CParams& P, int e) {
    const bf16_t* P1 = (const bf16_t*)(F.ws + WS_P1);
    bf16_t* Qc = (bf16_t*)(F.ws + WS_Q1); bf16_t* Kc = (bf16_t*)(F.ws + WS_K1); bf16_t* Vc = (bf16_t*)(F.ws + WS_V1);
    const float* t32 = (const float*)(F.ws + WS_TAB32);
    const int q16 = F.lane & 15, grp = F.lane >> 4;
    float gq[8], gk[8];
#pragma unroll
    for (int i = 0; i < 8; ++i) { gq[i] = P.g_qn_c[e * 128 + q16 * 8 + i]; gk[i] = P.g_kn_c[e * 128 + q16 * 8 + i]; }
    for (int t = F.vcu * 8 + F.wid; t < TT; t += F.G * 8) {
        const bool latent = t < TL; const int s = t & (SEQ - 1), row = s >> 6, col = s & 63; const int kr = krow_of(t);
        const bf16_t* p1 = P1 + (size_t)t * C_IN;
#pragma unroll
        for (int ps = 0; ps < 5; ++ps) {
            const bool isq = ps < 4; const int h = isq ? ps * 4 + grp : grp;
            float x[8]; ld8bf(p1 + (isq ? 0 : 2048) + h * 128 + q16 * 8, x);
            float sq = 0.f;
#pragma unroll
            for (int i = 0; i < 8; ++i) sq += x[i] * x[i];
            sq = grp16_sum(sq); const float r = rsqrtf(sq * (1.f / 128.f) + EPS);
#pragma unroll
            for (int i = 0; i < 8; ++i) x[i] *= r * (isq ? gq[i] : gk[i]);
            if (latent) rope8(x, q16, row, col, t32);
            st8bf(isq ? Qc + ((size_t)t * 16 + h) * 128 + q16 * 8 : Kc + ((size_t)kr * 4 + h) * 128 + q16 * 8, x); }
        *(u32x4*)(Vc + (size_t)kr * 512 + F.lane * 8) = *(const u32x4*)(p1 + 2560 + F.lane * 8);
    }
}

template <int DQK, int SDEPTH, int ldo, int NH, int NKVH, int NVH>
__device__ __forceinline__ void attn_phase(const Ctx& F, const bf16_t* Qbuf, const bf16_t* Kbuf, const bf16_t* Vbuf, bf16_t* OF, int ocol0, bool with_ctx) {
    constexpr int kv_div = NH / NKVH, v_div = NH / NVH;
    const int n_lat = NH * NB * 32, n_tot = n_lat + (with_ctx ? NH * NB : 0);
    constexpr int ldq = NH * DQK, ldk = NKVH * DQK, ldv = NVH * 128;
    for (int u = F.vcu; u < n_tot; u += F.G) {
        int b, h, qrow0, kstart, seq;
        if (u < n_lat) { const int bh = u >> 5, qb = u & 31; b = bh / NH; h = bh % NH; qrow0 = b * SEQ + qb * 256; kstart = b * KPB; seq = KPB; }
        else { const int bh = u - n_lat; b = bh / NH; h = bh % NH; qrow0 = TL + b * CTXL; kstart = b * KPB + SEQ; seq = CTXL; }
        const bf16_t* Qp = Qbuf + ((size_t)qrow0 * NH + h) * DQK;
        const bf16_t* Kp = Kbuf + ((size_t)kstart * NKVH + h / kv_div) * DQK;
        const bf16_t* Vp = Vbuf + ((size_t)kstart * NVH + h / v_div) * 128;
        bf16_t* Op = OF + (size_t)qrow0 * ldo + ocol0 + h * 128;
        if constexpr (SDEPTH == 0) att::attn_body_simple<DQK, (DQK == 192 ? MLA_QL : 0), ldq, ldk, ldv, ldo>(Qp, Kp, Vp, Op, seq, F.lds, F.wid);
        else att::attn_body<DQK, SDEPTH, (DQK == 192 ? MLA_QL : (DQK == 128 ? GQA_QL : 0)), ldq, ldk, ldv, ldo>(Qp, Kp, Vp, Op, seq, F.lds, F.wid);
    }
}

__device__ __forceinline__ void merge_even_phase(const Ctx& F, CParams& P, int e, int layer, int m_rows) {
    const bf16_t* OD = (const bf16_t*)(F.ws + WS_OF); bf16_t* AO = (bf16_t*)(F.ws + WS_AO);
    const float lam = ((const float*)(F.ws + WS_LAM))[e];
    const float lam_init = 0.8f - 0.6f * expf(-0.3f * (float)layer);
    const int q16 = F.lane & 15, grp = F.lane >> 4;
    float gs[8];
#pragma unroll
    for (int i = 0; i < 8; ++i) gs[i] = P.g_sub_b[e * 128 + q16 * 8 + i] * (1.f - lam_init);
    for (int t = F.vcu * 8 + F.wid; t < m_rows; t += F.G * 8) {
        const bf16_t* od = OD + (size_t)t * DM; bf16_t* ao = AO + (size_t)t * DM + 1024;
#pragma unroll
        for (int ps = 0; ps < 2; ++ps) { const int h = ps * 4 + grp;
            float o0[8], o1[8], d[8]; ld8bf(od + (2 * h) * 128 + q16 * 8, o0); ld8bf(od + (2 * h + 1) * 128 + q16 * 8, o1);
            float sq = 0.f;
#pragma unroll
            for (int i = 0; i < 8; ++i) { d[i] = o0[i] - lam * o1[i]; sq += d[i] * d[i]; }
            sq = grp16_sum(sq); const float r = rsqrtf(sq * (1.f / 128.f) + EPS);
#pragma unroll
            for (int i = 0; i < 8; ++i) d[i] *= r * gs[i];
            st8bf(ao + h * 128 + q16 * 8, d); }
    }
}

__device__ __forceinline__ void wave_lds_fence() { asm volatile("s_waitcnt lgkmcnt(0)" ::: "memory"); __builtin_amdgcn_wave_barrier(); asm volatile("" ::: "memory"); }
__device__ __forceinline__ unsigned fkey(float f) { const unsigned b = __float_as_uint(f); return b ^ ((unsigned)((int)b >> 31) | 0x80000000u); }
__device__ __forceinline__ float funkey(unsigned k) { return __uint_as_float((k & 0x80000000u) ? (k ^ 0x80000000u) : ~k); }
__device__ __forceinline__ unsigned umed3(unsigned a, unsigned b, unsigned c) { unsigned r; asm("v_med3_u32 %0, %1, %2, %3" : "=v"(r) : "v"(a), "v"(b), "v"(c)); return r; }
__device__ __forceinline__ void kins16(unsigned (&L)[16], unsigned k) {
#pragma unroll
    for (int p = 15; p >= 1; --p) L[p] = umed3(L[p - 1], L[p], k);
    L[0] = L[0] > k ? L[0] : k;
}
__device__ __forceinline__ void scan_set(unsigned (&L)[16], const bf16_t* qbase  , const bf16_t* kbase  , float* buf, int lane) {
    const int r32 = lane & 31, hi = lane >> 5;
#pragma unroll
    for (int p = 0; p < 16; ++p) L[p] = 0u;
    bf16x8 a0[8], a1[8];
    { const bf16_t* ap = qbase + (size_t)r32 * DM + hi * 8;
#pragma unroll
      for (int ks = 0; ks < 8; ++ks) { a0[ks] = *(const bf16x8*)(ap + ks * 16); a1[ks] = *(const bf16x8*)(ap + (size_t)32 * DM + ks * 16); } }
#pragma unroll 1
    for (int kb = 0; kb < 4; ++kb) {
        f32x16 acc0 = {}, acc1 = {};
        { const bf16_t* bp = kbase + (size_t)(kb * 32 + r32) * 128 + hi * 8;
          bf16x8 b[8];
#pragma unroll
          for (int ks = 0; ks < 8; ++ks) b[ks] = *(const bf16x8*)(bp + ks * 16);
#pragma unroll
          for (int ks = 0; ks < 8; ++ks) { acc0 = __builtin_amdgcn_mfma_f32_32x32x16_bf16(a0[ks], b[ks], acc0, 0, 0, 0); acc1 = __builtin_amdgcn_mfma_f32_32x32x16_bf16(a1[ks], b[ks], acc1, 0, 0, 0); } }
        wave_lds_fence();
#pragma unroll
        for (int r = 0; r < 16; ++r) { const int rowi = att::crow(r, hi); buf[rowi * 33 + r32] = acc0[r]; buf[(32 + rowi) * 33 + r32] = acc1[r]; }
        wave_lds_fence();
        const unsigned tb = 127u - (unsigned)(kb * 32);
#pragma unroll 8
        for (int k = 0; k < 32; ++k) kins16(L, (fkey(buf[lane * 33 + k]) & ~127u) | (tb - (unsigned)k));
    }
}
__device__ __forceinline__ void peer_select_phase(const Ctx& F, int layer, int m_rows) {
    const bf16_t* PQ = (const bf16_t*)(F.ws + WS_PQ); const bf16_t* SK = (const bf16_t*)(F.ws + WS_SUBK) + (size_t)layer * 8 * 2 * 128 * 128;
    int* PIDX = (int*)(F.ws + WS_PIDX); float* PG = (float*)(F.ws + WS_PG);
    float* buf = (float*)F.lds + F.wid * (64 * 33);
    const int lane = F.lane;
    const int nunits = (m_rows / 64) * 8;
    for (int u = F.vcu * 8 + F.wid; u < nunits; u += F.G * 8) {
        const int tile = u >> 3, h = u & 7, t0 = tile * 64;
        unsigned Ka[16], Kb[16];
        scan_set(Ka, PQ + (size_t)t0 * DM + h * 256, SK + (size_t)(h * 2) * 128 * 128, buf, lane);
        scan_set(Kb, PQ + (size_t)t0 * DM + h * 256 + 128, SK + (size_t)(h * 2 + 1) * 128 * 128, buf, lane);
        wave_lds_fence();
        float la[16], lb[16];
#pragma unroll
        for (int p = 0; p < 16; ++p) { la[p] = funkey(Ka[p] & ~127u); lb[p] = funkey(Kb[p] & ~127u);
            buf[lane * 33 + p] = __int_as_float(127 - (int)(Ka[p] & 127u)); buf[lane * 33 + 16 + p] = __int_as_float(127 - (int)(Kb[p] & 127u)); }
        wave_lds_fence();
        unsigned Kc[16];
#pragma unroll
        for (int p = 0; p < 16; ++p) Kc[p] = 0u;
#pragma unroll
        for (int r1 = 0; r1 < 16; ++r1)
#pragma unroll
            for (int r2 = 0; r2 < 16; ++r2) if ((r1 + 1) * (r2 + 1) <= 16) kins16(Kc, (fkey(la[r1] + lb[r2]) & ~255u) | (unsigned)(255 - (16 * r1 + r2)));
        float bv[16], sm = 0.f; unsigned idx[16];
#pragma unroll
        for (int p = 0; p < 16; ++p) { const int code = 255 - (int)(Kc[p] & 255u); bv[p] = funkey(Kc[p] & ~255u);
            idx[p] = (unsigned)(__float_as_int(buf[lane * 33 + (code >> 4)]) * 128 + __float_as_int(buf[lane * 33 + 16 + (code & 15)])); }
        const float bmax = bv[0];
#pragma unroll
        for (int p = 0; p < 16; ++p) { bv[p] = __expf(bv[p] - bmax); sm += bv[p]; }
        const float inv = 1.f / sm;
        const size_t o = ((size_t)(t0 + lane) * 8 + h) * 16;
#pragma unroll
        for (int q = 0; q < 4; ++q) { *(f32x4*)(PG + o + q * 4) = (f32x4){bv[q * 4] * inv, bv[q * 4 + 1] * inv, bv[q * 4 + 2] * inv, bv[q * 4 + 3] * inv};
            *(u32x4*)(PIDX + o + q * 4) = (u32x4){idx[q * 4], idx[q * 4 + 1], idx[q * 4 + 2], idx[q * 4 + 3]}; }
    }
}

__device__ __forceinline__ float gelu_tanh(float a) { const float u = 0.7978845608028654f * (a + 0.044715f * a * a * a); const float t = 1.f - 2.f / (1.f + __expf(2.f * u)); return 0.5f * a * (1.f + t); }
struct Row6 { u32x2 r[3]; };
__device__ __forceinline__ void ld_row6(Row6& R, const unsigned char* tab, int e, int lane) {
    const u32x2* rp = (const u32x2*)(tab + (size_t)e * EROW + (unsigned)lane * 24u);
    R.r[0] = rp[0]; R.r[1] = rp[1]; R.r[2] = rp[2];
}
__device__ __forceinline__ v32f dq_row6(const Row6& R) { const v6u w = {R.r[0].x, R.r[0].y, R.r[1].x, R.r[1].y, R.r[2].x, R.r[2].y}; return __builtin_amdgcn_cvt_scalef32_pk32_f32_fp6(w, 1.0f); }
__device__ __forceinline__ float dot_row6(const Row6& R, const float (&h)[32]) {
    const v32f f = dq_row6(R);
    float s0 = 0.f, s1 = 0.f, s2 = 0.f, s3 = 0.f;
#pragma unroll
    for (int i = 0; i < 8; ++i) { s0 = fmaf(f[i * 4 + 0], h[i * 4 + 0], s0); s1 = fmaf(f[i * 4 + 1], h[i * 4 + 1], s1); s2 = fmaf(f[i * 4 + 2], h[i * 4 + 2], s2); s3 = fmaf(f[i * 4 + 3], h[i * 4 + 3], s3); }
    const float s = (s0 + s1) + (s2 + s3);
    __builtin_amdgcn_sched_barrier(0);
    return s;
}
__device__ __forceinline__ void fma_row6(float (&out)[32], const Row6& R, float w) {
    const v32f f = dq_row6(R);
#pragma unroll
    for (int i = 0; i < 32; ++i) out[i] = fmaf(w, f[i], out[i]);
    __builtin_amdgcn_sched_barrier(0);
}
__device__ __forceinline__ float reduce4(float s0, float s1, float s2, float s3, int lane) {
    const bool hi = (lane & 32) != 0, b4 = (lane & 16) != 0;
    const float r0 = xor32_partner(hi ? s0 : s2, lane), r1 = xor32_partner(hi ? s1 : s3, lane);
    const float a0 = (hi ? s2 : s0) + r0, a1 = (hi ? s3 : s1) + r1;
    const float r = swz_xor<16>(b4 ? a0 : a1);
    float b = (b4 ? a1 : a0) + r;
    b += swz_xor<8>(b); b += swz_xor<4>(b); b += swz_xor<2>(b); b += swz_xor<1>(b);
    return b;
}
__device__ __forceinline__ float rl_f(float v, int l) { return __uint_as_float(__builtin_amdgcn_readlane(__float_as_uint(v), l)); }
__device__ __forceinline__ void wr_lane(float& dst, float val_uniform, int lane_uniform, int lane) { asm volatile("" : "+s"(lane_uniform)); dst = (lane == lane_uniform) ? val_uniform : dst; }
__device__ __forceinline__ void peer_expert_phase(const Ctx& F, CParams& P, int layer, int m_rows, bool last, bool dry) {
    const unsigned char* EU = F.ws + WS_EU + (size_t)layer * NEXP * EROW; const unsigned char* EV = F.ws + WS_EV + (size_t)layer * NEXP * EROW;
    const float* SU = (const float*)(F.ws + WS_SU) + (size_t)layer * NEXP; const float* SV = (const float*)(F.ws + WS_SV) + (size_t)layer * NEXP;
    const bf16_t* H = (const bf16_t*)(F.ws + WS_H); float* X = (float*)(F.ws + WS_X);
    const int* PIDX = (const int*)(F.ws + WS_PIDX); const float* PG = (const float*)(F.ws + WS_PG);
    const float* mod = (const float*)(F.ws + WS_MOD) + (size_t)layer * 3 * 12288;
    const int lane = F.lane;
    for (int t = F.vcu * 8 + F.wid; t < m_rows; t += F.G * 8) {
        float hf[32];
        { const u32x4* hp = (const u32x4*)(H + (size_t)t * DM + (unsigned)lane * 32u);
#pragma unroll
          for (int j = 0; j < 4; ++j) { const u32x4 w = hp[j];
#pragma unroll
              for (int q = 0; q < 4; ++q) { hf[j * 8 + q * 2] = bf_lo(w[q]); hf[j * 8 + q * 2 + 1] = bf_hi(w[q]); } } }
        int id[2]; float wv[2];
        id[0] = PIDX[(size_t)t * 128 + lane]; id[1] = PIDX[(size_t)t * 128 + 64 + lane];
#pragma unroll
        for (int half = 0; half < 2; ++half) {
            const int idr = id[half]; float acc = 0.f;
            const float gk = PG[(size_t)t * 128 + half * 64 + lane], su = SU[idr], sv = SV[idr];
            Row6 A[EB], B[EB];
#pragma unroll
            for (int q = 0; q < EB; ++q) ld_row6(A[q], EU, __builtin_amdgcn_readlane(idr, q), lane);
#pragma unroll 1
            for (int k = 0; k < 64; k += 2 * EB) {
#pragma unroll
                for (int q = 0; q < EB; ++q) ld_row6(B[q], EU, __builtin_amdgcn_readlane(idr, k + EB + q), lane);
#pragma unroll
                for (int g = 0; g < EB; g += 4) { const float b = reduce4(dot_row6(A[g], hf), dot_row6(A[g + 1], hf), dot_row6(A[g + 2], hf), dot_row6(A[g + 3], hf), lane);
#pragma unroll
                    for (int q = 0; q < 4; ++q) wr_lane(acc, rl_f(b, 16 * q), k + g + q, lane); }
                if (k + 2 * EB < 64) {
#pragma unroll
                    for (int q = 0; q < EB; ++q) ld_row6(A[q], EU, __builtin_amdgcn_readlane(idr, k + 2 * EB + q), lane); }
#pragma unroll
                for (int g = 0; g < EB; g += 4) { const float b = reduce4(dot_row6(B[g], hf), dot_row6(B[g + 1], hf), dot_row6(B[g + 2], hf), dot_row6(B[g + 3], hf), lane);
#pragma unroll
                    for (int q = 0; q < 4; ++q) wr_lane(acc, rl_f(b, 16 * q), k + EB + g + q, lane); }
            }
            wv[half] = gk * gelu_tanh(acc * su) * sv;
        }
        float out[32];
#pragma unroll
        for (int i = 0; i < 32; ++i) out[i] = 0.f;
#pragma unroll
        for (int half = 0; half < 2; ++half) {
            const int idr = id[half]; const float wr = wv[half];
            Row6 A[EB], B[EB];
#pragma unroll
            for (int q = 0; q < EB; ++q) ld_row6(A[q], EV, __builtin_amdgcn_readlane(idr, q), lane);
#pragma unroll 1
            for (int k = 0; k < 64; k += 2 * EB) {
#pragma unroll
                for (int q = 0; q < EB; ++q) ld_row6(B[q], EV, __builtin_amdgcn_readlane(idr, k + EB + q), lane);
#pragma unroll
                for (int q = 0; q < EB; ++q) fma_row6(out, A[q], rl_f(wr, k + q));
                if (k + 2 * EB < 64) {
#pragma unroll
                    for (int q = 0; q < EB; ++q) ld_row6(A[q], EV, __builtin_amdgcn_readlane(idr, k + 2 * EB + q), lane); }
#pragma unroll
                for (int q = 0; q < EB; ++q) fma_row6(out, B[q], rl_f(wr, k + EB + q));
            }
        }
        const int vs = vsel_of_row(t);
        const float* gate = mod + (size_t)vs * 12288 + 5 * DM;
        float* xr = X + (size_t)t * DM; float* dst = dry ? (float*)(F.ws + WS_OF) + (size_t)t * DM : (last ? P.out + (size_t)t * DM : xr);
        float ssq = 0.f;
        const unsigned lo32 = (unsigned)lane * 32u;
#pragma unroll
        for (int q = 0; q < 8; ++q) { const unsigned c = lo32 + q * 4; const f32x4 xo = *(const f32x4*)(xr + c), g = *(const f32x4*)(gate + c);
            f32x4 y; y[0] = xo[0] + g[0] * out[q * 4 + 0]; y[1] = xo[1] + g[1] * out[q * 4 + 1]; y[2] = xo[2] + g[2] * out[q * 4 + 2]; y[3] = xo[3] + g[3] * out[q * 4 + 3];
            *(f32x4*)(dst + c) = y;
            out[q * 4 + 0] = y[0]; out[q * 4 + 1] = y[1]; out[q * 4 + 2] = y[2]; out[q * 4 + 3] = y[3];
            ssq += y[0] * y[0] + y[1] * y[1] + y[2] * y[2] + y[3] * y[3]; }
        if (!last && !dry) {
            const float rstd = rsqrtf(wave_sum(ssq) * (1.f / DM) + EPS);
            const float* gn = P.g_norm1 + (size_t)(layer + 1) * DM;
            const float* shf = mod + (size_t)3 * 12288 + (size_t)vs * 12288; const float* scl = shf + DM;
            bf16_t* hrow = (bf16_t*)(F.ws + WS_H) + (size_t)t * DM;
#pragma unroll
            for (int j = 0; j < 4; ++j) { u32x4 w;
#pragma unroll
                for (int q = 0; q < 2; ++q) { const unsigned c = lo32 + j * 8 + q * 4; const f32x4 g = *(const f32x4*)(gn + c), sc = *(const f32x4*)(scl + c), sh = *(const f32x4*)(shf + c);
                    float y[4];
#pragma unroll
                    for (int e2 = 0; e2 < 4; ++e2) y[e2] = (out[j * 8 + q * 4 + e2] * rstd * g[e2]) * (1.f + sc[e2]) + sh[e2];
                    w[q * 2] = cvt_pk_bf16(y[0], y[1]); w[q * 2 + 1] = cvt_pk_bf16(y[2], y[3]); }
                *(u32x4*)(hrow + lo32 + j * 8) = w; }
        }
    }
}

constexpr int N_PHASES = 1 + 2 * 11 + 2 * 9 - 3;
__global__ void __launch_bounds__(512, 2) mk_fwd(Params Pval) {
    extern __shared__ __attribute__((aligned(16))) unsigned char lds_raw[];
    LAS unsigned char* ldsl = (LAS unsigned char*)lds_raw;
    volatile LAS unsigned* misc = (volatile LAS unsigned*)(ldsl + LDS_MISC);
    if (threadIdx.x < 16) misc[threadIdx.x] = 0u;
    __syncthreads();
    XcdBarrier bar = xcd_barrier_post((unsigned*)(Pval.ws + WS_CTL) + 1024, misc);
    const int wid0 = __builtin_amdgcn_readfirstlane((int)threadIdx.x >> 6);
    const int lo = Pval.ph_lo, hi = Pval.ph_hi; int ph = 0;
#define MKCTX() Ctx F; { const int lane_ = fresh_lane(); int wid_ = wid0; asm volatile("" : "+s"(wid_)); const int tid_ = wid_ * 64 + lane_; F.tid = tid_; F.lane = lane_; F.wid = wid_; \
        int G_ = gridDim.x, bx_ = blockIdx.x; asm volatile("" : "+s"(G_), "+s"(bx_)); F.G = G_; F.vcu = (G_ % 8 == 0) ? (bx_ % 8) * (G_ / 8) + bx_ / 8 : bx_; F.bx = bx_; } \
        unsigned long long kp_ = (unsigned long long)__builtin_amdgcn_kernarg_segment_ptr(); asm volatile("" : "+s"(kp_)); CParams& P = *(CParams*)kp_; \
        F.ws = P.ws; F.lds = (char*)lds_raw; unsigned char* ws = F.ws; (void)ws; \
        bf16_t* Hb = (bf16_t*)(ws + WS_H); bf16_t* P1 = (bf16_t*)(ws + WS_P1); float* X = (float*)(ws + WS_X); const float* mod = (const float*)(ws + WS_MOD); (void)Hb; (void)P1; (void)X; (void)mod;
#define PHASE(cls, ...) do { if (ph >= lo && ph < hi) { if constexpr ((PH_MASK >> (cls)) & 1u) { \
        if constexpr ((PH_DOUBLE >> (cls)) & 1u) { const bool dry = true; (void)dry; MKCTX(); __VA_ARGS__; __syncthreads(); } \
        { const bool dry = false; (void)dry; MKCTX(); __VA_ARGS__; } } if (ph + 1 < hi) { int w0_ = wid0; asm volatile("" : "+s"(w0_)); xcd_barrier(bar, w0_ == 0 && fresh_lane() == 0); } } ++ph; } while (0)

    PHASE(0, prologue_phase(F, P));
#pragma unroll 1
    for (int layer = 0; layer < DEPTH; ++layer) {
        const int e = layer >> 1; const bool even = (layer & 1) == 0, lastl = layer == DEPTH - 1;
        const int m_post = lastl ? TL : TT;
        if (layer == 0) PHASE(1, norm_phase(F, P, layer, 0, TT));
        PHASE(2, { const bf16_t* W = even ? (const bf16_t*)(ws + WS_WINAB) + (size_t)e * AB_INP * DM : (const bf16_t*)(ws + WS_WINC) + (size_t)e * C_IN * DM;
                const int N = even ? AB_INP : C_IN;
                pg8::Gemm g{Hb, W, TT, N, DM, DM}; pg8::StaticOrder S; S.init(TT, N, F.G, F.bx);
                pg8::EpiBf16 E{P1, N};
                pg8::gemm_phase<pg8::EpiBf16, pg8::StaticOrder>(ldsl, g, S, E, F.wid); });
        if (even) {
            PHASE(3, { { pg8::Gemm g{P1, (const bf16_t*)(ws + WS_WUQ) + (size_t)e * 1536 * 768, TT, 1536, 768, AB_INP}; pg8::StaticOrder S; S.init(TT, 1536, F.G, F.bx);
                      pg8::EpiBf16 E{(bf16_t*)(ws + WS_QA), 1536};
                      pg8::gemm_phase<pg8::EpiBf16, pg8::StaticOrder>(ldsl, g, S, E, F.wid); }
                    { pg8::Gemm g{P1 + 768, (const bf16_t*)(ws + WS_WUKV) + (size_t)e * 2048 * 512, TT, 2048, 512, AB_INP}; pg8::StaticOrder S; S.init(TT, 2048, F.G, F.bx);
                      pg8::EpiBf16 E{(bf16_t*)(ws + WS_KV), 2048};
                      pg8::gemm_phase<pg8::EpiBf16, pg8::StaticOrder>(ldsl, g, S, E, F.wid); } });
            PHASE(4, qkv_even_phase(F, P, e));
            PHASE(5, { if constexpr (ATT_SEL & 1) attn_phase<192, MLA_SD, 2048, 8, 8, 8>(F, (const bf16_t*)(ws + WS_Q1), (const bf16_t*)(ws + WS_K1), (const bf16_t*)(ws + WS_V1), (bf16_t*)(ws + WS_AO), 0, !lastl);
                    if constexpr (ATT_SEL & 2) attn_phase<64, 2, 2048, 16, 16, 8>(F, (const bf16_t*)(ws + WS_Q2), (const bf16_t*)(ws + WS_K2), (const bf16_t*)(ws + WS_V2), (bf16_t*)(ws + WS_OF), 0, !lastl); });
            PHASE(6, merge_even_phase(F, P, e, layer, m_post));
        } else {
            PHASE(7, qkv_odd_phase(F, P, e));
            PHASE(8, attn_phase<128, GQA_SD, 2048, 16, 4, 4>(F, (const bf16_t*)(ws + WS_Q1), (const bf16_t*)(ws + WS_K1), (const bf16_t*)(ws + WS_V1), (bf16_t*)(ws + WS_AO), 0, !lastl));
        }
        PHASE(10, { const bf16_t* W = even ? (const bf16_t*)(ws + WS_WOUTAB) + (size_t)e * DM * DM : (const bf16_t*)(ws + WS_WOUTC) + (size_t)e * DM * DM;
                pg8::Gemm g{(const bf16_t*)(ws + WS_AO), W, m_post, DM, DM, DM}; pg8::StaticOrder S; S.init(m_post, DM, F.G, F.bx);
                pg8::EpiResid E{X, mod + (size_t)layer * 3 * 12288, 2};
                pg8::gemm_phase<pg8::EpiResid, pg8::StaticOrder>(ldsl, g, S, E, F.wid); });
        PHASE(1, norm_phase(F, P, layer, 1, m_post));
        PHASE(11, { pg8::Gemm g{Hb, (const bf16_t*)(ws + WS_WPQ) + (size_t)layer * DM * DM, m_post, DM, DM, DM}; pg8::StaticOrder S; S.init(m_post, DM, F.G, F.bx);
                pg8::EpiBf16 E{(bf16_t*)(ws + WS_PQ), DM};
                pg8::gemm_phase<pg8::EpiBf16, pg8::StaticOrder>(ldsl, g, S, E, F.wid); });
        PHASE(12, peer_select_phase(F, layer, m_post));
        PHASE(13, peer_expert_phase(F, P, layer, m_post, lastl, dry));
    }
#undef PHASE
}

extern "C" void kernel_launch(void* const* d_in, const int* in_sizes, int n_in, void* d_out, int out_size, void* d_ws, size_t ws_size, hipStream_t stream) {
    static int grid = 0;
    if (grid == 0) {
        if (n_in != 28 || ws_size < WS_END) { fprintf(stderr, "kernel_launch: expected 28 inputs and >= %zu bytes of workspace, got %d / %zu\n", (size_t)WS_END, n_in, ws_size); grid = -1; return; }
        int dev = 0, cus = 0, per_cu = 0;
        if (hipGetDevice(&dev) != hipSuccess || hipDeviceGetAttribute(&cus, hipDeviceAttributeMultiprocessorCount, dev) != hipSuccess) { grid = -1; return; }
        if (hipFuncSetAttribute((const void*)mk_fwd, hipFuncAttributeMaxDynamicSharedMemorySize, LDS_BYTES) != hipSuccess) { fprintf(stderr, "kernel_launch: hipFuncSetAttribute failed\n"); grid = -1; return; }
        if (hipOccupancyMaxActiveBlocksPerMultiprocessor(&per_cu, (const void*)mk_fwd, 512, LDS_BYTES) != hipSuccess || per_cu < 1) fprintf(stderr, "kernel_launch: occupancy query says %d\n", per_cu);
        (void)hipGetLastError();
        grid = cus;
    }
    if (grid < 0) return;
    (void)hipMemsetAsync((char*)d_ws + WS_CTL, 0, CTL_BYTES, stream);
    Params p{};
    const float** pf = (const float**)&p;
    for (int i = 0; i < 28; ++i) pf[i] = (const float*)d_in[i];
    p.out = (float*)d_out; p.ws = (unsigned char*)d_ws;
#if MK_PER_PHASE_LAUNCH
    for (int i = 0; i < N_PHASES; ++i) { p.ph_lo = i; p.ph_hi = i + 1; hipLaunchKernelGGL(mk_fwd, dim3(grid), dim3(512), LDS_BYTES, stream, p); }
#else
    p.ph_lo = 0; p.ph_hi = N_PHASES;
    hipLaunchKernelGGL(mk_fwd, dim3(grid), dim3(512), LDS_BYTES, stream, p);
#endif
    const hipError_t le = hipPeekAtLastError();
    if (le != hipSuccess) fprintf(stderr, "kernel_launch: launch failed: %s\n", hipGetErrorName(le));
}
```

Baseline: 13.56 ms.

## Drop softmax max tracking using QK-norm score bounds, fold scale into Q, repipeline PEER

Computes per-layer upper bounds on attention logits from the QK-norm gains, and when the bound is small runs an attention variant that skips running-max tracking and rescaling, since exp2 cannot overflow. The softmax scale and log2(e) are folded into the Q normalization so scores arrive pre-scaled. The PEER expert phase is restructured to prefetch the next token's indices, hidden row and gates, and runs both halves of the down/up passes as one continuous software-pipelined segment loop, replacing sched_barriers with fake register dependencies. An optional pipelined PV path with split LDS reads is added but is off by default. Skipping the max relies on the gain-derived bound and falls back to the simple kernel otherwise, which would be slower.

```diff
diff --git a/kernel.hip b/kernel.hip
--- a/kernel.hip
+++ b/kernel.hip
@@ -17,6 +17,9 @@
 #endif
 #ifndef EB
 #define EB 4
+#endif
+#ifndef PV_PIPE
+#define PV_PIPE 0
 #endif
 #ifndef MLA_SD
 #define MLA_SD 1
@@ -384,6 +387,10 @@
     PK4(p0, 0, pa0); PK4(p0, 8, pa1); PK4(p1, 0, pa2); PK4(p1, 8, pa3);
 #undef PK4
 }
+__device__ __forceinline__ void partialSM_nm(f32x16& p0) {
+#pragma unroll
+    for (int r = 0; r < 16; ++r) p0[r] = __builtin_amdgcn_exp2f(p0[r]);
+}
 template <int DQK, int QL>
 __device__ __forceinline__ void qkt(f32x16& p0, f32x16& p1, const char* Ks, const bf16x8 (&qr)[DQK / 16 - QL], const char* qpark, int r32, int hi) {
     constexpr int RS = DQK * 2 + 16, NQR = DQK / 16 - QL, GRP = (DQK > 128) ? QKT_GRP : DQK / 16;
@@ -420,11 +427,34 @@
 __device__ __forceinline__ void pv_d0(f32x16* o, int vb, bf16x8 pa0, bf16x8 pa1, bf16x8 pa2, bf16x8 pa3) {
     pv_one<0>(o[0], vb, pa0, pa1, pa2, pa3); pv_one<1>(o[1], vb, pa0, pa1, pa2, pa3); pv_one<2>(o[2], vb, pa0, pa1, pa2, pa3); pv_one<3>(o[3], vb, pa0, pa1, pa2, pa3);
 }
+struct VFrag { s16x4 l0, h0, l1, h1, l2, h2, l3, h3; };
+template <int D0> __device__ __forceinline__ void pv_rd(VFrag& f, int vb) {
+    f.l0 = tr_read<v_rd_off(D0, 0, 0)>(vb); f.h0 = tr_read<v_rd_off(D0, 0, 1)>(vb); f.l1 = tr_read<v_rd_off(D0, 1, 0)>(vb); f.h1 = tr_read<v_rd_off(D0, 1, 1)>(vb);
+    f.l2 = tr_read<v_rd_off(D0, 2, 0)>(vb); f.h2 = tr_read<v_rd_off(D0, 2, 1)>(vb); f.l3 = tr_read<v_rd_off(D0, 3, 0)>(vb); f.h3 = tr_read<v_rd_off(D0, 3, 1)>(vb);
+}
+__device__ __forceinline__ void pv_mm(f32x16& od, const VFrag& f, bf16x8 pa0, bf16x8 pa1, bf16x8 pa2, bf16x8 pa3) {
+#define PK(L, H) (bf16x8){L[0], L[1], L[2], L[3], H[0], H[1], H[2], H[3]}
+    od = __builtin_amdgcn_mfma_f32_32x32x16_bf16(pa0, PK(f.l0, f.h0), od, 0, 0, 0);
+    od = __builtin_amdgcn_mfma_f32_32x32x16_bf16(pa1, PK(f.l1, f.h1), od, 0, 0, 0);
+    od = __builtin_amdgcn_mfma_f32_32x32x16_bf16(pa2, PK(f.l2, f.h2), od, 0, 0, 0);
+    od = __builtin_amdgcn_mfma_f32_32x32x16_bf16(pa3, PK(f.l3, f.h3), od, 0, 0, 0);
+#undef PK
+}
+__device__ __forceinline__ void pv_d0_pipe(f32x16* o, int vb, bf16x8 pa0, bf16x8 pa1, bf16x8 pa2, bf16x8 pa3) {
+    VFrag fa, fb;
+    pv_rd<0>(fa, vb); pv_rd<1>(fb, vb);
+    asm volatile("s_waitcnt lgkmcnt(8)" ::: "memory"); SBAR(); pv_mm(o[0], fa, pa0, pa1, pa2, pa3); SBAR();
+    pv_rd<2>(fa, vb);
+    asm volatile("s_waitcnt lgkmcnt(8)" ::: "memory"); SBAR(); pv_mm(o[1], fb, pa0, pa1, pa2, pa3); SBAR();
+    pv_rd<3>(fb, vb);
+    asm volatile("s_waitcnt lgkmcnt(8)" ::: "memory"); SBAR(); pv_mm(o[2], fa, pa0, pa1, pa2, pa3); SBAR();
+    asm volatile("s_waitcnt lgkmcnt(0)" ::: "memory"); SBAR(); pv_mm(o[3], fb, pa0, pa1, pa2, pa3);
+}
 template <int DQK> struct ScaleOf { static constexpr float scale = DQK == 192 ? 0.07216878364870322f : (DQK == 128 ? 0.08838834764831845f : 0.125f); };
-template <int DQK, int SDEPTH, int QL, int ldq, int ldk, int ldv, int ldo>
+template <int DQK, int SDEPTH, int QL, bool NOMAX, int ldq, int ldk, int ldv, int ldo>
 __device__ __forceinline__ void attn_body(const bf16_t* __restrict__ Qb, const bf16_t* __restrict__ Kh, const bf16_t* __restrict__ Vh,
-                                          bf16_t* __restrict__ Ob, int seq, char* lds, int tid_in) {
-    constexpr float C = ScaleOf<DQK>::scale * 1.4426950408889634f, thr_raw = THR / ScaleOf<DQK>::scale;
+                                          bf16_t* __restrict__ Ob, int seq, char* lds, int tid_in, const float negMC) {
+    constexpr float C = 1.0f, thr_raw = THR * 1.4426950408889634f;
     constexpr int RS = DQK * 2 + 16  , SHM_K = KVBLK * RS, NKP = DQK / 64, KPR = DQK / 8;
     const int tid_l = tid_in * 64 + fresh_lane();
     const int tid = tid_l, wid = tid_in  , lane = tid & 63, r32 = lane & 31, hi = lane >> 5;
@@ -450,34 +480,35 @@
     _Pragma("unroll") for (int _q = 0; _q < NKP; ++_q) *(bf16x8*)(K_lds + (b) * SHM_K + klds[_q]) = sk[i][_q]; } while (0)
 #define SWAIT() do { if constexpr (SDEPTH == 2) { if constexpr (NKP == 1) asm volatile("s_waitcnt vmcnt(3)" ::: "memory"); else if constexpr (NKP == 2) asm volatile("s_waitcnt vmcnt(4)" ::: "memory"); else asm volatile("s_waitcnt vmcnt(5)" ::: "memory"); } \
     else asm volatile("s_waitcnt vmcnt(0)" ::: "memory"); } while (0)
-#define RESC(a) do { if (__any((a) < 1.f)) { if (hi == 0) al_l[r32] = (a); asm volatile("s_waitcnt lgkmcnt(0)" ::: "memory"); \
+#define PVD0(...) do { if constexpr (PV_PIPE != 0) pv_d0_pipe(__VA_ARGS__); else pv_d0(__VA_ARGS__); } while (0)
+#define RESC(a) do { if constexpr (!NOMAX) if (__any((a) < 1.f)) { if (hi == 0) al_l[r32] = (a); asm volatile("s_waitcnt lgkmcnt(0)" ::: "memory"); \
     _Pragma("unroll") for (int d = 0; d < 4; ++d) _Pragma("unroll") for (int r = 0; r < 16; ++r) o[d][r] *= al_l[crow(r, hi)]; } } while (0)
     f32x16 pA0, pA1, pB0, pB1; float mnA, mnB, alA, alB; bf16x8 pa0, pa1, pa2, pa3; const int NT = seq / KVBLK;
     constexpr int SE = 0, SO = SDEPTH - 1;
     SLOAD(SE, 0); asm volatile("s_waitcnt vmcnt(0)" ::: "memory"); SWRITE(0, SE); __syncthreads();
-    qkt<DQK, QL>(pA0, pA1, K_lds, qr, qpark, r32, hi); partialSM(pA0, pA1, m_reg, mnA, alA, C, thr_raw);
+    qkt<DQK, QL>(pA0, pA1, K_lds, qr, qpark, r32, hi); if constexpr (NOMAX) { partialSM_nm(pA0); alA = 1.f; } else partialSM(pA0, pA1, m_reg, mnA, alA, C, thr_raw);
     SLOAD(SO, KVBLK); if constexpr (SDEPTH == 2) { if (2 < NT) SLOAD(SE, 2 * KVBLK); }
     SWAIT(); SWRITE(1, SO); __syncthreads();
     for (int j = 1; j + 1 < NT; j += 2) {
         SBAR(); qkt<DQK, QL>(pB0, pB1, K_lds + SHM_K, qr, qpark, r32, hi);
         finishSM(pA0, pA1, alA, l_reg, pa0, pa1, pa2, pa3); SBAR();
         SLOAD(SO, (j + SDEPTH) * KVBLK); SBAR();
-        pv_d0(o, vb0, pa0, pa1, pa2, pa3); partialSM(pB0, pB1, m_reg, mnB, alB, C, thr_raw);
+        PVD0(o, vb0, pa0, pa1, pa2, pa3); if constexpr (NOMAX) { partialSM_nm(pB0); alB = 1.f; } else partialSM(pB0, pB1, m_reg, mnB, alB, C, thr_raw);
         __syncthreads(); SWAIT(); SWRITE(0, SE);
         RESC(alB); __syncthreads();
         SBAR(); qkt<DQK, QL>(pA0, pA1, K_lds, qr, qpark, r32, hi);
         finishSM(pB0, pB1, alB, l_reg, pa0, pa1, pa2, pa3); SBAR();
         if (SDEPTH == 1 || j + 3 < NT) SLOAD(SE, (j + 1 + SDEPTH) * KVBLK); SBAR();
-        pv_d0(o, vb0 + SHM_V, pa0, pa1, pa2, pa3); partialSM(pA0, pA1, m_reg, mnA, alA, C, thr_raw);
+        PVD0(o, vb0 + SHM_V, pa0, pa1, pa2, pa3); if constexpr (NOMAX) { partialSM_nm(pA0); alA = 1.f; } else partialSM(pA0, pA1, m_reg, mnA, alA, C, thr_raw);
         __syncthreads(); SWAIT(); SWRITE(1, SO);
         RESC(alA); __syncthreads();
     }
     SBAR(); qkt<DQK, QL>(pB0, pB1, K_lds + SHM_K, qr, qpark, r32, hi);
     finishSM(pA0, pA1, alA, l_reg, pa0, pa1, pa2, pa3); SBAR();
-    pv_d0(o, vb0, pa0, pa1, pa2, pa3); partialSM(pB0, pB1, m_reg, mnB, alB, C, thr_raw);
+    PVD0(o, vb0, pa0, pa1, pa2, pa3); if constexpr (NOMAX) { partialSM_nm(pB0); alB = 1.f; } else partialSM(pB0, pB1, m_reg, mnB, alB, C, thr_raw);
     __syncthreads(); RESC(alB);
     finishSM(pB0, pB1, alB, l_reg, pa0, pa1, pa2, pa3); SBAR();
-    pv_d0(o, vb0 + SHM_V, pa0, pa1, pa2, pa3);
+    PVD0(o, vb0 + SHM_V, pa0, pa1, pa2, pa3);
     if (hi == 0) li_l[r32] = l_reg; asm volatile("s_waitcnt lgkmcnt(0)" ::: "memory");
     float rli[16];
 #pragma unroll
@@ -496,11 +527,12 @@
 #undef SWRITE
 #undef SWAIT
 #undef RESC
+#undef PVD0
 }
 template <int DQK, int QL, int ldq, int ldk, int ldv, int ldo>
 __device__ __forceinline__ void attn_body_simple(const bf16_t* __restrict__ Qb, const bf16_t* __restrict__ Kh, const bf16_t* __restrict__ Vh,
                                                  bf16_t* __restrict__ Ob, int seq, char* lds, int tid_in) {
-    constexpr float C = ScaleOf<DQK>::scale * 1.4426950408889634f, thr_raw = THR / ScaleOf<DQK>::scale;
+    constexpr float C = 1.0f, thr_raw = THR * 1.4426950408889634f;
     constexpr int RS = DQK * 2 + 16  , SHM_K = KVBLK * RS, NKP = DQK / 64, KPR = DQK / 8;
     const int tid_l = tid_in * 64 + fresh_lane();
     const int tid = tid_l, wid = tid_in  , lane = tid & 63, r32 = lane & 31, hi = lane >> 5;
@@ -685,6 +717,17 @@
         float* t16 = (float*)(ws + WS_TAB16); float* t32 = (float*)(ws + WS_TAB32);
         for (int i = F.tid; i < 128 * 16; i += 512) { const int pos = i >> 4, f = i & 15; const float fr = powf(10000.f, -(float)f / 16.f); const float a = (float)pos * fr; float s, c; sincosf(a, &s, &c); t16[i * 2] = c; t16[i * 2 + 1] = s; }
         for (int i = F.tid; i < 128 * 32; i += 512) { const int pos = i >> 5, f = i & 31; const float fr = powf(10000.f, -(float)f / 32.f); const float a = (float)pos * fr; float s, c; sincosf(a, &s, &c); t32[i * 2] = c; t32[i * 2 + 1] = s; }
+        if (F.wid == 2) { float* bnd = (float*)(ws + WS_LAM) + 4;
+            for (int e2 = 0; e2 < 2; ++e2) {
+                float ga = 0.f, gb = 0.f, gc = 0.f, gd = 0.f, ge = 0.f, gf = 0.f;
+                for (int i = F.lane; i < 192; i += 64) { ga = fmaxf(ga, fabsf(P.g_qn_a[e2 * 192 + i])); gb = fmaxf(gb, fabsf(P.g_kn_a[e2 * 192 + i])); }
+                gc = fabsf(P.g_qn_b[e2 * 64 + F.lane]); gd = fabsf(P.g_kn_b[e2 * 64 + F.lane]);
+                for (int i = F.lane; i < 128; i += 64) { ge = fmaxf(ge, fabsf(P.g_qn_c[e2 * 128 + i])); gf = fmaxf(gf, fabsf(P.g_kn_c[e2 * 128 + i])); }
+                ga = wave_max(ga); gb = wave_max(gb); gc = wave_max(gc); gd = wave_max(gd); ge = wave_max(ge); gf = wave_max(gf);
+                if (F.lane == 0) { bnd[(2 * e2) * 2 + 0] = 1.03f * 13.856406f * ga * gb;
+                                   bnd[(2 * e2) * 2 + 1] = 1.03f * 8.f * gc * gd;
+                                   bnd[(2 * e2 + 1) * 2 + 0] = 1.03f * 11.313708f * ge * gf;
+                                   bnd[(2 * e2 + 1) * 2 + 1] = 0.f; } } }
         if (F.wid < 2) { const float* lv = P.lam_vec + F.wid * 256; const float d1 = wave_sum(lv[F.lane] * lv[64 + F.lane]), d2 = wave_sum(lv[128 + F.lane] * lv[192 + F.lane]);
             const float lam_init = 0.8f - 0.6f * expf(-0.3f * (float)(2 * F.wid));
             if (F.lane == 0) ((float*)(ws + WS_LAM))[F.wid] = expf(d1) - expf(d2) + lam_init; }
@@ -784,10 +827,11 @@
 #pragma unroll
             for (int i = 0; i < 4; ++i) { xr[i] *= rstd_q; sq += xr[i] * xr[i]; }
             sq = grp16_sum(sq); const float r = rsqrtf(sq * (1.f / 192.f) + EPS);
-#pragma unroll
-            for (int i = 0; i < 8; ++i) xn[i] *= r * gq_n[i];
-#pragma unroll
-            for (int i = 0; i < 4; ++i) xr[i] *= r * gq_r[i];
+            const float rq = r * (0.07216878364870322f * LOG2E);
+#pragma unroll
+            for (int i = 0; i < 8; ++i) xn[i] *= rq * gq_n[i];
+#pragma unroll
+            for (int i = 0; i < 4; ++i) xr[i] *= rq * gq_r[i];
             if (latent) rope4(xr, q16, row, col, t16);
             bf16_t* dst = Qm + ((size_t)t * 8 + h) * 192; st8bf(dst + q16 * 8, xn); st4bf(dst + 128 + q16 * 4, xr); }
 #pragma unroll
@@ -811,7 +855,7 @@
             float x[4]; ld4bf(p1 + 1344 + hm * 64 + q16 * 4, x);
             float sq = grp16_sum(x[0] * x[0] + x[1] * x[1] + x[2] * x[2] + x[3] * x[3]); float r = rsqrtf(sq * (1.f / 64.f) + EPS);
 #pragma unroll
-            for (int i = 0; i < 4; ++i) x[i] *= r * gqd[i];
+            for (int i = 0; i < 4; ++i) x[i] *= r * (0.125f * LOG2E) * gqd[i];
             if (latent) rope4(x, q16, row, col, t16);
             st4bf(Qd + ((size_t)t * 16 + hm) * 64 + q16 * 4, x);
             ld4bf(p1 + 2368 + hm * 64 + q16 * 4, x);
@@ -844,7 +888,7 @@
             for (int i = 0; i < 8; ++i) sq += x[i] * x[i];
             sq = grp16_sum(sq); const float r = rsqrtf(sq * (1.f / 128.f) + EPS);
 #pragma unroll
-            for (int i = 0; i < 8; ++i) x[i] *= r * (isq ? gq[i] : gk[i]);
+            for (int i = 0; i < 8; ++i) x[i] *= r * (isq ? gq[i] * (0.08838834764831845f * LOG2E) : gk[i]);
             if (latent) rope8(x, q16, row, col, t32);
             st8bf(isq ? Qc + ((size_t)t * 16 + h) * 128 + q16 * 8 : Kc + ((size_t)kr * 4 + h) * 128 + q16 * 8, x); }
         *(u32x4*)(Vc + (size_t)kr * 512 + F.lane * 8) = *(const u32x4*)(p1 + 2560 + F.lane * 8);
@@ -852,7 +896,9 @@
 }
 
 template <int DQK, int SDEPTH, int ldo, int NH, int NKVH, int NVH>
-__device__ __forceinline__ void attn_phase(const Ctx& F, const bf16_t* Qbuf, const bf16_t* Kbuf, const bf16_t* Vbuf, bf16_t* OF, int ocol0, bool with_ctx) {
+__device__ __forceinline__ void attn_phase(const Ctx& F, const bf16_t* Qbuf, const bf16_t* Kbuf, const bf16_t* Vbuf, bf16_t* OF, int ocol0, bool with_ctx, const float bound  ) {
+    const bool nomax = bound < 60.f;
+    const float negMC = 0.f;
     constexpr int kv_div = NH / NKVH, v_div = NH / NVH;
     const int n_lat = NH * NB * 32, n_tot = n_lat + (with_ctx ? NH * NB : 0);
     constexpr int ldq = NH * DQK, ldk = NKVH * DQK, ldv = NVH * 128;
@@ -865,7 +911,8 @@
         const bf16_t* Vp = Vbuf + ((size_t)kstart * NVH + h / v_div) * 128;
         bf16_t* Op = OF + (size_t)qrow0 * ldo + ocol0 + h * 128;
         if constexpr (SDEPTH == 0) att::attn_body_simple<DQK, (DQK == 192 ? MLA_QL : 0), ldq, ldk, ldv, ldo>(Qp, Kp, Vp, Op, seq, F.lds, F.wid);
-        else att::attn_body<DQK, SDEPTH, (DQK == 192 ? MLA_QL : (DQK == 128 ? GQA_QL : 0)), ldq, ldk, ldv, ldo>(Qp, Kp, Vp, Op, seq, F.lds, F.wid);
+        else { if (nomax) att::attn_body<DQK, SDEPTH, (DQK == 192 ? MLA_QL : (DQK == 128 ? GQA_QL : 0)), true, ldq, ldk, ldv, ldo>(Qp, Kp, Vp, Op, seq, F.lds, F.wid, negMC);
+               else att::attn_body_simple<DQK, 0, ldq, ldk, ldv, ldo>(Qp, Kp, Vp, Op, seq, F.lds, F.wid); }
     }
 }
 
@@ -972,21 +1019,21 @@
     const u32x2* rp = (const u32x2*)(tab + (size_t)e * EROW + (unsigned)lane * 24u);
     R.r[0] = rp[0]; R.r[1] = rp[1]; R.r[2] = rp[2];
 }
-__device__ __forceinline__ v32f dq_row6(const Row6& R) { const v6u w = {R.r[0].x, R.r[0].y, R.r[1].x, R.r[1].y, R.r[2].x, R.r[2].y}; return __builtin_amdgcn_cvt_scalef32_pk32_f32_fp6(w, 1.0f); }
-__device__ __forceinline__ float dot_row6(const Row6& R, const float (&h)[32]) {
-    const v32f f = dq_row6(R);
+__device__ __forceinline__ v32f dq_row6(const Row6& R, float dep) { unsigned r0 = R.r[0].x; asm volatile("" : "+v"(r0) : "v"(dep));
+    const v6u w = {r0, R.r[0].y, R.r[1].x, R.r[1].y, R.r[2].x, R.r[2].y}; return __builtin_amdgcn_cvt_scalef32_pk32_f32_fp6(w, 1.0f); }
+__device__ __forceinline__ float dot_row6(const Row6& R, const float (&h)[32], float& chain) {
+    const v32f f = dq_row6(R, chain);
     float s0 = 0.f, s1 = 0.f, s2 = 0.f, s3 = 0.f;
 #pragma unroll
     for (int i = 0; i < 8; ++i) { s0 = fmaf(f[i * 4 + 0], h[i * 4 + 0], s0); s1 = fmaf(f[i * 4 + 1], h[i * 4 + 1], s1); s2 = fmaf(f[i * 4 + 2], h[i * 4 + 2], s2); s3 = fmaf(f[i * 4 + 3], h[i * 4 + 3], s3); }
     const float s = (s0 + s1) + (s2 + s3);
-    __builtin_amdgcn_sched_barrier(0);
+    chain = s;
     return s;
 }
 __device__ __forceinline__ void fma_row6(float (&out)[32], const Row6& R, float w) {
-    const v32f f = dq_row6(R);
+    const v32f f = dq_row6(R, out[0]);
 #pragma unroll
     for (int i = 0; i < 32; ++i) out[i] = fmaf(w, f[i], out[i]);
-    __builtin_amdgcn_sched_barrier(0);
 }
 __device__ __forceinline__ float reduce4(float s0, float s1, float s2, float s3, int lane) {
     const bool hi = (lane & 32) != 0, b4 = (lane & 16) != 0;
@@ -1006,62 +1053,67 @@
     const int* PIDX = (const int*)(F.ws + WS_PIDX); const float* PG = (const float*)(F.ws + WS_PG);
     const float* mod = (const float*)(F.ws + WS_MOD) + (size_t)layer * 3 * 12288;
     const int lane = F.lane;
-    for (int t = F.vcu * 8 + F.wid; t < m_rows; t += F.G * 8) {
+    const int t0 = F.vcu * 8 + F.wid, tstride = F.G * 8;
+    if (t0 >= m_rows) return;
+    int id0 = PIDX[(size_t)t0 * 128 + lane], id1 = PIDX[(size_t)t0 * 128 + 64 + lane];
+    u32x4 hp4[4]; float gk0, gk1;
+    { const u32x4* hp = (const u32x4*)(H + (size_t)t0 * DM + (unsigned)lane * 32u);
+#pragma unroll
+      for (int j = 0; j < 4; ++j) hp4[j] = hp[j]; }
+    gk0 = PG[(size_t)t0 * 128 + lane]; gk1 = PG[(size_t)t0 * 128 + 64 + lane];
+    Row6 A[4], B[4];
+#pragma unroll
+    for (int q = 0; q < 4; ++q) ld_row6(A[q], EU, __builtin_amdgcn_readlane(id0, q), lane);
+    for (int t = t0; t < m_rows; t += tstride) {
+        const int tn = t + tstride; const int tq = tn < m_rows ? tn : t;
         float hf[32];
-        { const u32x4* hp = (const u32x4*)(H + (size_t)t * DM + (unsigned)lane * 32u);
-#pragma unroll
-          for (int j = 0; j < 4; ++j) { const u32x4 w = hp[j];
-#pragma unroll
-              for (int q = 0; q < 4; ++q) { hf[j * 8 + q * 2] = bf_lo(w[q]); hf[j * 8 + q * 2 + 1] = bf_hi(w[q]); } } }
-        int id[2]; float wv[2];
-        id[0] = PIDX[(size_t)t * 128 + lane]; id[1] = PIDX[(size_t)t * 128 + 64 + lane];
-#pragma unroll
-        for (int half = 0; half < 2; ++half) {
-            const int idr = id[half]; float acc = 0.f;
-            const float gk = PG[(size_t)t * 128 + half * 64 + lane], su = SU[idr], sv = SV[idr];
-            Row6 A[EB], B[EB];
-#pragma unroll
-            for (int q = 0; q < EB; ++q) ld_row6(A[q], EU, __builtin_amdgcn_readlane(idr, q), lane);
+#pragma unroll
+        for (int j = 0; j < 4; ++j)
+#pragma unroll
+            for (int q = 0; q < 4; ++q) { hf[j * 8 + q * 2] = bf_lo(hp4[j][q]); hf[j * 8 + q * 2 + 1] = bf_hi(hp4[j][q]); }
+        const float cgk0 = gk0, cgk1 = gk1;
+        const float su0 = SU[id0], sv0 = SV[id0], su1 = SU[id1], sv1 = SV[id1];
+        const int nid0 = PIDX[(size_t)tq * 128 + lane], nid1 = PIDX[(size_t)tq * 128 + 64 + lane];
+        { const u32x4* hp = (const u32x4*)(H + (size_t)tq * DM + (unsigned)lane * 32u);
+#pragma unroll
+          for (int j = 0; j < 4; ++j) hp4[j] = hp[j]; }
+        gk0 = PG[(size_t)tq * 128 + lane]; gk1 = PG[(size_t)tq * 128 + 64 + lane];
+        float wv0 = 0.f, wv1 = 0.f;
+        float out[32];
+#pragma unroll
+        for (int i = 0; i < 32; ++i) out[i] = 0.f;
+#pragma unroll
+        for (int seg = 0; seg < 4; ++seg) {
+            const int idc = (seg & 1) ? id1 : id0;
+            const int idn = (seg == 0) ? id1 : (seg == 1 ? id0 : (seg == 2 ? id1 : nid0));
+            const unsigned char* tabc = seg < 2 ? EU : EV; const unsigned char* tabn = (seg == 0 || seg == 3) ? EU : EV;
+            const float wr = (seg & 1) ? wv1 : wv0;
+            float acc = 0.f, chain = 0.f;
 #pragma unroll 1
-            for (int k = 0; k < 64; k += 2 * EB) {
-#pragma unroll
-                for (int q = 0; q < EB; ++q) ld_row6(B[q], EU, __builtin_amdgcn_readlane(idr, k + EB + q), lane);
-#pragma unroll
-                for (int g = 0; g < EB; g += 4) { const float b = reduce4(dot_row6(A[g], hf), dot_row6(A[g + 1], hf), dot_row6(A[g + 2], hf), dot_row6(A[g + 3], hf), lane);
-#pragma unroll
-                    for (int q = 0; q < 4; ++q) wr_lane(acc, rl_f(b, 16 * q), k + g + q, lane); }
-                if (k + 2 * EB < 64) {
-#pragma unroll
-                    for (int q = 0; q < EB; ++q) ld_row6(A[q], EU, __builtin_amdgcn_readlane(idr, k + 2 * EB + q), lane); }
-#pragma unroll
-                for (int g = 0; g < EB; g += 4) { const float b = reduce4(dot_row6(B[g], hf), dot_row6(B[g + 1], hf), dot_row6(B[g + 2], hf), dot_row6(B[g + 3], hf), lane);
-#pragma unroll
-                    for (int q = 0; q < 4; ++q) wr_lane(acc, rl_f(b, 16 * q), k + EB + g + q, lane); }
+            for (int k = 0; k < 64; k += 8) {
+#pragma unroll
+                for (int q = 0; q < 4; ++q) ld_row6(B[q], tabc, __builtin_amdgcn_readlane(idc, k + 4 + q), lane);
+                if (seg < 2) { const float d0 = dot_row6(A[0], hf, chain), d1 = dot_row6(A[1], hf, chain), d2 = dot_row6(A[2], hf, chain), d3 = dot_row6(A[3], hf, chain); const float b = reduce4(d0, d1, d2, d3, lane);
+#pragma unroll
+                    for (int q = 0; q < 4; ++q) wr_lane(acc, rl_f(b, 16 * q), k + q, lane); }
+                else {
+#pragma unroll
+                    for (int q = 0; q < 4; ++q) fma_row6(out, A[q], rl_f(wr, k + q)); }
+                { const bool nx = k + 8 >= 64;
+#pragma unroll
+                  for (int q = 0; q < 4; ++q) { const int ec = __builtin_amdgcn_readlane(idc, (k + 8 + q) & 63), en = __builtin_amdgcn_readlane(idn, q);
+                      ld_row6(A[q], nx ? tabn : tabc, nx ? en : ec, lane); } }
+                if (seg < 2) { const float d0 = dot_row6(B[0], hf, chain), d1 = dot_row6(B[1], hf, chain), d2 = dot_row6(B[2], hf, chain), d3 = dot_row6(B[3], hf, chain); const float b = reduce4(d0, d1, d2, d3, lane);
+#pragma unroll
+                    for (int q = 0; q < 4; ++q) wr_lane(acc, rl_f(b, 16 * q), k + 4 + q, lane); }
+                else {
+#pragma unroll
+                    for (int q = 0; q < 4; ++q) fma_row6(out, B[q], rl_f(wr, k + 4 + q)); }
             }
-            wv[half] = gk * gelu_tanh(acc * su) * sv;
+            if (seg == 0) wv0 = cgk0 * gelu_tanh(acc * su0) * sv0;
+            if (seg == 1) wv1 = cgk1 * gelu_tanh(acc * su1) * sv1;
         }
-        float out[32];
-#pragma unroll
-        for (int i = 0; i < 32; ++i) out[i] = 0.f;
-#pragma unroll
-        for (int half = 0; half < 2; ++half) {
-            const int idr = id[half]; const float wr = wv[half];
-            Row6 A[EB], B[EB];
-#pragma unroll
-            for (int q = 0; q < EB; ++q) ld_row6(A[q], EV, __builtin_amdgcn_readlane(idr, q), lane);
-#pragma unroll 1
-            for (int k = 0; k < 64; k += 2 * EB) {
-#pragma unroll
-                for (int q = 0; q < EB; ++q) ld_row6(B[q], EV, __builtin_amdgcn_readlane(idr, k + EB + q), lane);
-#pragma unroll
-                for (int q = 0; q < EB; ++q) fma_row6(out, A[q], rl_f(wr, k + q));
-                if (k + 2 * EB < 64) {
-#pragma unroll
-                    for (int q = 0; q < EB; ++q) ld_row6(A[q], EV, __builtin_amdgcn_readlane(idr, k + 2 * EB + q), lane); }
-#pragma unroll
-                for (int q = 0; q < EB; ++q) fma_row6(out, B[q], rl_f(wr, k + EB + q));
-            }
-        }
+        id0 = nid0; id1 = nid1;
         const int vs = vsel_of_row(t);
         const float* gate = mod + (size_t)vs * 12288 + 5 * DM;
         float* xr = X + (size_t)t * DM; float* dst = dry ? (float*)(F.ws + WS_OF) + (size_t)t * DM : (last ? P.out + (size_t)t * DM : xr);
@@ -1129,12 +1181,12 @@
                       pg8::EpiBf16 E{(bf16_t*)(ws + WS_KV), 2048};
                       pg8::gemm_phase<pg8::EpiBf16, pg8::StaticOrder>(ldsl, g, S, E, F.wid); } });
             PHASE(4, qkv_even_phase(F, P, e));
-            PHASE(5, { if constexpr (ATT_SEL & 1) attn_phase<192, MLA_SD, 2048, 8, 8, 8>(F, (const bf16_t*)(ws + WS_Q1), (const bf16_t*)(ws + WS_K1), (const bf16_t*)(ws + WS_V1), (bf16_t*)(ws + WS_AO), 0, !lastl);
-                    if constexpr (ATT_SEL & 2) attn_phase<64, 2, 2048, 16, 16, 8>(F, (const bf16_t*)(ws + WS_Q2), (const bf16_t*)(ws + WS_K2), (const bf16_t*)(ws + WS_V2), (bf16_t*)(ws + WS_OF), 0, !lastl); });
+            PHASE(5, { if constexpr (ATT_SEL & 1) attn_phase<192, MLA_SD, 2048, 8, 8, 8>(F, (const bf16_t*)(ws + WS_Q1), (const bf16_t*)(ws + WS_K1), (const bf16_t*)(ws + WS_V1), (bf16_t*)(ws + WS_AO), 0, !lastl, ((const float*)(ws + WS_LAM))[4 + layer * 2]);
+                    if constexpr (ATT_SEL & 2) attn_phase<64, 2, 2048, 16, 16, 8>(F, (const bf16_t*)(ws + WS_Q2), (const bf16_t*)(ws + WS_K2), (const bf16_t*)(ws + WS_V2), (bf16_t*)(ws + WS_OF), 0, !lastl, ((const float*)(ws + WS_LAM))[4 + layer * 2 + 1]); });
             PHASE(6, merge_even_phase(F, P, e, layer, m_post));
         } else {
             PHASE(7, qkv_odd_phase(F, P, e));
-            PHASE(8, attn_phase<128, GQA_SD, 2048, 16, 4, 4>(F, (const bf16_t*)(ws + WS_Q1), (const bf16_t*)(ws + WS_K1), (const bf16_t*)(ws + WS_V1), (bf16_t*)(ws + WS_AO), 0, !lastl));
+            PHASE(8, attn_phase<128, GQA_SD, 2048, 16, 4, 4>(F, (const bf16_t*)(ws + WS_Q1), (const bf16_t*)(ws + WS_K1), (const bf16_t*)(ws + WS_V1), (bf16_t*)(ws + WS_AO), 0, !lastl, ((const float*)(ws + WS_LAM))[4 + layer * 2]));
         }
         PHASE(10, { const bf16_t* W = even ? (const bf16_t*)(ws + WS_WOUTAB) + (size_t)e * DM * DM : (const bf16_t*)(ws + WS_WOUTC) + (size_t)e * DM * DM;
                 pg8::Gemm g{(const bf16_t*)(ws + WS_AO), W, m_post, DM, DM, DM}; pg8::StaticOrder S; S.init(m_post, DM, F.G, F.bx);
```

Result: faster. 13.07 ms (-3.6%).
